# Kernel tuning notes

Measured on AMD Instinct MI355X. Metric: run time of the kernel, lower is better.

Reference implementation:

```python
"""Hybrid diffusion-backbone layer over latent tokens.

Per layer (post-norm, DeepNorm residual scaling, adaLN modulation from SiLU(c)):
  1. first half-step SwiGLU FFN (macaron), residual weight 1/2
  2. parallel head groups reading one modulated input through one combined input projection:
       group A: 2-D neighbourhood attention (min(8,ROWS) x 16 clamped window, learned 2-D relative bias)
                whose latent queries also attend to all context keys in the same softmax
       group B: bidirectional S5 (complex diagonal 64-dim state per 16-channel group, ZOH, associative scan),
                each latent scan starting from its direction's final context state, then GELU + GLU
     outputs concatenated over head groups into one output projection
  3. second half-step SwiGLU FFN (macaron), residual weight 1/2
The context prefix (ctx, modulated by c_ctx) passes through the same weights and reads only context tokens.

Inputs:  x (BATCH, SEQ, D_MODEL), c (BATCH, D_MODEL), ctx (BATCH, CTX_LEN, D_MODEL), c_ctx (D_MODEL,), params.
Output:  latent stream (BATCH, SEQ, D_MODEL).
"""
import math
import jax
import jax.numpy as jnp
from jax import lax

D_MODEL = 1024
BATCH = 8
SEQ = 4096
DEPTH = 1

GRID_W = 64
CTX_LEN = 256
MIX_W = D_MODEL
NA_W = MIX_W // 2
NA_DH = 64
NA_HEADS = NA_W // NA_DH
NA_KR = 8
NA_KC = 16
S5_W = MIX_W - NA_W
S5_CG = 16
S5_G = S5_W // S5_CG
S5_P = 64
D_FF = ((8 * D_MODEL // 3 + 255) // 256) * 256
IN_COLS = 3 * NA_W + S5_W
DN_ALPHA = (2.0 * DEPTH) ** 0.25
DN_BETA = (8.0 * DEPTH) ** -0.25
LN_EPS = 1e-6
DT_MIN = 1e-3
DT_MAX = 1e-1


def layer_norm(x, g, b):
    xf = x.astype(jnp.float32)
    mu = jnp.mean(xf, axis=-1, keepdims=True)
    var = jnp.mean(jnp.square(xf - mu), axis=-1, keepdims=True)
    return ((xf - mu) * lax.rsqrt(var + LN_EPS)).astype(x.dtype) * g + b


def post_norm(stream, update, g, b):
    return layer_norm(DN_ALPHA * stream + update, g, b)


def modulate(h, shift, scale):
    return h * (1 + scale) + shift


def swiglu(h, w_up, w_down):
    a, g = jnp.split(h @ w_up, 2, axis=-1)
    return (jax.nn.silu(g) * a) @ w_down


def neighborhood_attention(q, k, v, k_ctx, v_ctx, rpb):
    B, S, H, Dh = q.shape
    rows = S // GRID_W
    kr = min(NA_KR, rows)
    kc = NA_KC
    n_win = kr * kc
    scale = Dh ** -0.5
    qg = q.reshape(B, rows, GRID_W, H, Dh)
    kg = k.reshape(B, rows, GRID_W, H, Dh)
    vg = v.reshape(B, rows, GRID_W, H, Dh)
    cols = jnp.arange(GRID_W)
    col_start = jnp.clip(cols - kc // 2, 0, GRID_W - kc)
    col_idx = col_start[:, None] + jnp.arange(kc)[None, :]
    col_off = col_idx - cols[:, None] + (NA_KC - 1)
    rpb_c = rpb[:, :, col_off]

    def row_block(r):
        r0 = jnp.clip(r - NA_KR // 2, 0, rows - kr)
        qr = lax.dynamic_index_in_dim(qg, r, axis=1, keepdims=False)
        kb = lax.dynamic_slice_in_dim(kg, r0, kr, axis=1)[:, :, col_idx]
        vb = lax.dynamic_slice_in_dim(vg, r0, kr, axis=1)[:, :, col_idx]
        row_off = r0 + jnp.arange(kr) - r + (NA_KR - 1)
        bias = jnp.transpose(rpb_c[:, row_off], (0, 2, 1, 3))
        s_win = jnp.einsum('bwhd,biwjhd->bhwij', qr, kb) * scale + bias
        s_ctx = jnp.einsum('bwhd,bchd->bhwc', qr, k_ctx) * scale
        s = jnp.concatenate([s_win.reshape(B, H, GRID_W, n_win), s_ctx], axis=-1)
        p = jax.nn.softmax(s.astype(jnp.float32), axis=-1).astype(q.dtype)
        p_win = p[..., :n_win].reshape(B, H, GRID_W, kr, kc)
        return (jnp.einsum('bhwij,biwjhd->bwhd', p_win, vb)
                + jnp.einsum('bhwc,bchd->bwhd', p[..., n_win:], v_ctx))

    o = lax.map(row_block, jnp.arange(rows))
    return jnp.moveaxis(o, 0, 1).reshape(B, S, H * Dh)


def context_attention(q, k, v):
    B, L, H, Dh = q.shape
    s = jnp.einsum('bqhd,bkhd->bhqk', q, k) * (Dh ** -0.5)
    p = jax.nn.softmax(s.astype(jnp.float32), axis=-1).astype(q.dtype)
    return jnp.einsum('bhqk,bkhd->bqhd', p, v).reshape(B, L, H * Dh)


def s5_discretise(a_re, a_im, log_dt, b_re, b_im):
    lam = lax.complex(a_re.astype(jnp.float32), a_im.astype(jnp.float32))
    dt = jnp.exp(log_dt.astype(jnp.float32))[:, None]
    a_bar = jnp.exp(lam * dt)
    b = lax.complex(b_re.astype(jnp.float32), b_im.astype(jnp.float32))
    b_bar = ((a_bar - 1.0) / lam)[..., None] * b
    return a_bar, b_bar


def _linear_combine(left, right):
    a_l, b_l = left
    a_r, b_r = right
    return a_r * a_l, a_r * b_l + b_r


def s5_scan(u, a_bar, b_bar, h0, reverse):
    bu = jnp.einsum('gpc,blgc->blgp', b_bar, u.astype(jnp.complex64))
    if h0 is not None:
        edge = -1 if reverse else 0
        bu = bu.at[:, edge].add(a_bar * h0)
    a_seq = jnp.broadcast_to(a_bar, (1, u.shape[1]) + a_bar.shape)
    _, h = lax.associative_scan(_linear_combine, (a_seq, bu), axis=1, reverse=reverse)
    return h


def s5_readout(c_mat, h):
    return jnp.einsum('gcp,blgp->blgc', c_mat, h).real


def s5_glu(y, w_glu, b_glu):
    g = jax.nn.gelu(y)
    return g * jax.nn.sigmoid(g @ w_glu + b_glu)


def s5_mixer(u, u_c, a_re, a_im, log_dt, b_re, b_im, c_re, c_im, d, w_glu, b_glu, with_ctx_out):
    B, S, _ = u.shape
    L = u_c.shape[1]
    ug = u.reshape(B, S, S5_G, S5_CG)
    ucg = u_c.reshape(B, L, S5_G, S5_CG)
    y = d * ug
    y_c = d * ucg if with_ctx_out else None
    for direction in range(2):
        rev = direction == 1
        a_bar, b_bar = s5_discretise(a_re[direction], a_im[direction], log_dt[direction],
                                     b_re[direction], b_im[direction])
        c_mat = lax.complex(c_re[direction].astype(jnp.float32), c_im[direction].astype(jnp.float32))
        h_ctx = s5_scan(ucg, a_bar, b_bar, None, rev)
        h0 = h_ctx[:, 0] if rev else h_ctx[:, -1]
        h_lat = s5_scan(ug, a_bar, b_bar, h0, rev)
        y = y + s5_readout(c_mat, h_lat).astype(y.dtype)
        if with_ctx_out:
            y_c = y_c + s5_readout(c_mat, h_ctx).astype(y_c.dtype)
    y = s5_glu(y.reshape(B, S, S5_W), w_glu, b_glu)
    y_c = s5_glu(y_c.reshape(B, L, S5_W), w_glu, b_glu) if with_ctx_out else None
    return y, y_c


def parallel_mixer(h, h_c, w_in, rpb, a_re, a_im, log_dt, b_re, b_im, c_re, c_im, d,
                   w_glu, b_glu, w_out, with_ctx_out):
    B, S, _ = h.shape
    L = h_c.shape[1]
    splits = [NA_W, 2 * NA_W, 3 * NA_W]
    q, k, v, u = jnp.split(h @ w_in, splits, axis=-1)
    q_c, k_c, v_c, u_c = jnp.split(h_c @ w_in, splits, axis=-1)

    def heads(t):
        return t.reshape(t.shape[0], t.shape[1], NA_HEADS, NA_DH)

    y_na = neighborhood_attention(heads(q), heads(k), heads(v), heads(k_c), heads(v_c), rpb)
    y_s5, y_s5_c = s5_mixer(u, u_c, a_re, a_im, log_dt, b_re, b_im, c_re, c_im, d,
                            w_glu, b_glu, with_ctx_out)
    y = jnp.concatenate([y_na, y_s5], axis=-1) @ w_out
    if with_ctx_out:
        y_na_c = context_attention(heads(q_c), heads(k_c), heads(v_c))
        y_c = jnp.concatenate([y_na_c, y_s5_c], axis=-1) @ w_out
    else:
        y_c = None
    return y, y_c


def setup_inputs(seed: int = 0) -> dict:
    key = jax.random.key(seed)
    ks = jax.random.split(key, 26)
    f32 = jnp.float32

    def nrm(k, shape, s):
        return jax.random.normal(k, shape, f32) * s

    D = D_MODEL
    return {
        'x': nrm(ks[0], (BATCH, SEQ, D), 1.0),
        'c': nrm(ks[1], (BATCH, D), 1.0),
        'ctx': nrm(ks[2], (BATCH, CTX_LEN, D), 1.0),
        'c_ctx': nrm(ks[3], (D,), 1.0),
        'w_ada': nrm(ks[4], (DEPTH, D, 9 * D), 0.5 * D ** -0.5),
        'b_ada': nrm(ks[5], (DEPTH, 9 * D), 0.02),
        'ln_g': 1.0 + nrm(ks[6], (DEPTH, 3, D), 0.02),
        'ln_b': nrm(ks[7], (DEPTH, 3, D), 0.02),
        'ffn1_w_up': nrm(ks[8], (DEPTH, D, 2 * D_FF), D ** -0.5),
        'ffn1_w_down': nrm(ks[9], (DEPTH, D_FF, D), DN_BETA * D_FF ** -0.5),
        'w_in': nrm(ks[10], (DEPTH, D, IN_COLS), D ** -0.5),
        'na_rpb': nrm(ks[11], (DEPTH, NA_HEADS, 2 * NA_KR - 1, 2 * NA_KC - 1), 0.02),
        's5_a_re': -0.5 + nrm(ks[12], (DEPTH, 2, S5_G, S5_P), 0.01),
        's5_a_im': math.pi * jnp.arange(S5_P, dtype=f32) + nrm(ks[13], (DEPTH, 2, S5_G, S5_P), 0.01),
        's5_log_dt': jax.random.uniform(ks[14], (DEPTH, 2, S5_G), f32, math.log(DT_MIN), math.log(DT_MAX)),
        's5_b_re': nrm(ks[15], (DEPTH, 2, S5_G, S5_P, S5_CG), (2 * S5_CG) ** -0.5),
        's5_b_im': nrm(ks[16], (DEPTH, 2, S5_G, S5_P, S5_CG), (2 * S5_CG) ** -0.5),
        's5_c_re': nrm(ks[17], (DEPTH, 2, S5_G, S5_CG, S5_P), (2 * S5_P) ** -0.5),
        's5_c_im': nrm(ks[18], (DEPTH, 2, S5_G, S5_CG, S5_P), (2 * S5_P) ** -0.5),
        's5_d': nrm(ks[19], (DEPTH, S5_G, S5_CG), 1.0),
        's5_w_glu': nrm(ks[20], (DEPTH, S5_W, S5_W), S5_W ** -0.5),
        's5_b_glu': nrm(ks[21], (DEPTH, S5_W), 0.02),
        'w_out': nrm(ks[22], (DEPTH, MIX_W, D), DN_BETA * MIX_W ** -0.5),
        'ffn2_w_up': nrm(ks[23], (DEPTH, D, 2 * D_FF), D ** -0.5),
        'ffn2_w_down': nrm(ks[24], (DEPTH, D_FF, D), DN_BETA * D_FF ** -0.5),
    }


def reference(x, c, ctx, c_ctx, w_ada, b_ada, ln_g, ln_b, ffn1_w_up, ffn1_w_down, w_in, na_rpb,
              s5_a_re, s5_a_im, s5_log_dt, s5_b_re, s5_b_im, s5_c_re, s5_c_im, s5_d,
              s5_w_glu, s5_b_glu, w_out, ffn2_w_up, ffn2_w_down):
    h_c = ctx
    for layer in range(DEPTH):
        last = layer == DEPTH - 1
        mod = jnp.split((jax.nn.silu(c) @ w_ada[layer] + b_ada[layer])[:, None, :], 9, axis=-1)
        mod_c = jnp.split(jax.nn.silu(c_ctx) @ w_ada[layer] + b_ada[layer], 9, axis=-1)

        x = post_norm(x, 0.5 * mod[2] * swiglu(modulate(x, mod[0], mod[1]), ffn1_w_up[layer], ffn1_w_down[layer]),
                      ln_g[layer, 0], ln_b[layer, 0])
        h_c = post_norm(h_c, 0.5 * mod_c[2] * swiglu(modulate(h_c, mod_c[0], mod_c[1]),
                                                     ffn1_w_up[layer], ffn1_w_down[layer]),
                        ln_g[layer, 0], ln_b[layer, 0])

        y, y_c = parallel_mixer(modulate(x, mod[3], mod[4]), modulate(h_c, mod_c[3], mod_c[4]),
                                w_in[layer], na_rpb[layer], s5_a_re[layer], s5_a_im[layer], s5_log_dt[layer],
                                s5_b_re[layer], s5_b_im[layer], s5_c_re[layer], s5_c_im[layer], s5_d[layer],
                                s5_w_glu[layer], s5_b_glu[layer], w_out[layer], not last)
        x = post_norm(x, mod[5] * y, ln_g[layer, 1], ln_b[layer, 1])

        x = post_norm(x, 0.5 * mod[8] * swiglu(modulate(x, mod[6], mod[7]), ffn2_w_up[layer], ffn2_w_down[layer]),
                      ln_g[layer, 2], ln_b[layer, 2])
        if not last:
            h_c = post_norm(h_c, mod_c[5] * y_c, ln_g[layer, 1], ln_b[layer, 1])
            h_c = post_norm(h_c, 0.5 * mod_c[8] * swiglu(modulate(h_c, mod_c[6], mod_c[7]),
                                                         ffn2_w_up[layer], ffn2_w_down[layer]),
                            ln_g[layer, 2], ln_b[layer, 2])
    return x
```

## Files before the change

kernel.hip:

```cpp
#include <hip/hip_runtime.h>
#include <hip/hip_cooperative_groups.h>
#include <cstdio>
namespace cg = cooperative_groups;

#define LAS __attribute__((address_space(3)))
#define DEVI __device__ __forceinline__
typedef unsigned short bf16_t;
typedef short bf16x8 __attribute__((ext_vector_type(8)));
typedef short s16x4 __attribute__((ext_vector_type(4)));
typedef float f32x4 __attribute__((ext_vector_type(4)));
typedef float f32x2 __attribute__((ext_vector_type(2)));
typedef unsigned u32x4 __attribute__((ext_vector_type(4)));
typedef unsigned u32x2 __attribute__((ext_vector_type(2)));

#ifndef PH_MASK
#define PH_MASK 0x7fff
#endif
#define PH_ON(k) (((PH_MASK) >> (k)) & 1)
#ifndef REP0
#define REP0 1
#endif
#ifndef REP1
#define REP1 1
#endif
#ifndef REP2
#define REP2 1
#endif
#ifndef REP3
#define REP3 1
#endif
#ifndef REP4
#define REP4 1
#endif
#ifndef REP5
#define REP5 1
#endif
#ifndef REP6
#define REP6 1
#endif
#ifndef REP7
#define REP7 1
#endif
#ifndef REP8
#define REP8 1
#endif
#ifndef REP9
#define REP9 1
#endif
#ifndef REP10
#define REP10 1
#endif
#ifndef REP11
#define REP11 1
#endif
#ifndef REP12
#define REP12 1
#endif
#ifndef REP13
#define REP13 1
#endif
#ifndef REP14
#define REP14 1
#endif
#ifndef SYNC_REP
#define SYNC_REP 1
#endif
#ifndef N_LAUNCH_MODE
#define N_LAUNCH_MODE 1
#endif

constexpr int D = 1024, SEQ = 4096, NB = 8, CTXL = 256, DFF = 2816;
constexpr int MLAT = NB * SEQ, MCTX = NB * CTXL, MALL = MLAT + MCTX;
constexpr int UR_ROWS = 1280, UR_LD = 768;
constexpr int NPHASE = 15;
constexpr float ALPHA = 1.189207115002721f;
constexpr float LOG2E = 1.4426950408889634f;
constexpr int LDS_MAIN = 131072, LDS_BYTES = LDS_MAIN + 16;

struct Params {
    const float *x, *c, *ctx, *c_ctx, *w_ada, *b_ada, *ln_g, *ln_b, *w_up1, *w_dn1, *w_in, *rpb;
    const float *a_re, *a_im, *log_dt, *b_re, *b_im, *c_re, *c_im, *s5d, *w_glu, *b_glu, *w_out, *w_up2, *w_dn2;
    float* out;
    float* mod;
    bf16_t *wup1t, *wdn1t, *wint, *wglut, *woutt, *wup2t, *wdn2t;
    float* kt;
    bf16_t* wE;
    bf16_t* wY;
    bf16_t* A;
    float* V;
    bf16_t* hid;
    bf16_t* qkv;
    bf16_t* Ur;
    float* E;
    float* stats;
    unsigned* bar;
    int ph_lo, ph_hi;
};

DEVI unsigned cvt_pk_bf16(float lo, float hi) { unsigned r; asm volatile("v_cvt_pk_bf16_f32 %0, %1, %2" : "=v"(r) : "v"(lo), "v"(hi)); return r; }
DEVI float bf2f(unsigned short b) { return __uint_as_float(((unsigned)b) << 16); }
DEVI float fast_sigmoid(float v) { return __builtin_amdgcn_rcpf(1.0f + __builtin_amdgcn_exp2f(-v * LOG2E)); }
DEVI float gelu_tanh(float v) { const float z = 0.7978845608028654f * (v + 0.044715f * v * v * v); return v * fast_sigmoid(2.0f * z); }

namespace pg8 {
constexpr int BM = 256, BK = 64, HALF = 128, HTB = HALF * BK * 2, STAGE_BYTES = 8 * HTB, NXCD = 8, WGM = 8;
DEVI int lds_byte(int r, int c) { const int st = (r >> 4) * 2 + (c >> 5), rr = r & 15, cc = c & 31, ob = rr * 64 + cc * 2; return st * 1024 + (ob ^ (((ob >> 9) & 1) << 5)); }
DEVI void stage_rc(int b, int& R, int& C) { const int st = b / 1024, sb = b % 1024, swz = sb ^ (((sb >> 9) & 1) << 5); R = (st >> 1) * 16 + swz / 64; C = (st & 1) * 32 + (swz % 64) / 2; }
DEVI int perm32(int rho) { const int n = rho >> 4, i = rho & 15; return 8 * (i >> 2) + 4 * n + (i & 3); }
struct Unit { int pm, pn; };
struct Gemm { const bf16_t* A; const bf16_t* Bt; int lda, ldb, K; };

struct StaticOrder {
    int nM, nN, nwg, G, c;
    DEVI void init(int M, int N, int G_, int c_) { nM = M / BM; nN = N / BM; nwg = nM * nN; G = G_; c = c_; }
    DEVI bool next(int i, Unit& u) const {
        const long L = (long)i * G + c; if (L >= nwg) return false;
        int wgid = (int)L; { const int q = nwg / NXCD, r = nwg % NXCD, xcd = wgid % NXCD, off = wgid / NXCD; wgid = (xcd < r ? xcd * (q + 1) : r * (q + 1) + (xcd - r) * q) + off; }
        const int nig = WGM * nN, gid = wgid / nig, fm = gid * WGM, gsz = (nM - fm) < WGM ? (nM - fm) : WGM;
        u.pm = fm + ((wgid % nig) % gsz); u.pn = (wgid % nig) / gsz; return true;
    }
    DEVI void a_ready(const Unit&) const {}
    DEVI void done(const Unit&) const {}
};
struct GroupOrder {
    int ng, mt, nt, mstride, nstride, G, c;
    DEVI bool next(int i, Unit& u) const {
        const long L = (long)i * G + c; if (L >= (long)ng * mt * nt) return false;
        const int per = mt * nt, g = (int)L / per, rem = (int)L % per;
        u.pm = g * mstride + rem % mt; u.pn = g * nstride + rem / mt; return true;
    }
    DEVI void a_ready(const Unit&) const {}
    DEVI void done(const Unit&) const {}
};

template <class Epi, class Sched>
DEVI void gemm_phase(LAS unsigned char* lds, const Gemm g, const Sched& S, const Epi& E) {
    const int tid = threadIdx.x, wid = __builtin_amdgcn_readfirstlane(tid >> 6), lane = tid & 63, wr = wid >> 2, wc = wid & 3, fr = lane & 15, fq = lane >> 4;
    const int K = g.K, nt = K / BK;
    unsigned voffA[2], voffB[2];
#pragma unroll
    for (int i = 0; i < 2; ++i) { int R, C; stage_rc(tid * 16 + i * 8192, R, C); const int Rb = Epi::PERM ? ((R & ~31) + perm32(R & 31)) : R;
        voffA[i] = (unsigned)(R * g.lda + C) * 2u; voffB[i] = (unsigned)(Rb * g.ldb + C) * 2u; }
    const size_t kstep = (size_t)(BK * 2);
    const size_t hstepA = (size_t)HALF * g.lda * 2, hstepB = (size_t)HALF * g.ldb * 2;
    const size_t tstepA = 2 * hstepA, tstepB = 2 * hstepB;
    const unsigned ldsw = (unsigned)wid * 1024u;
    const int aoff = lds_byte(wr * 64 + fr, fq * 8), boff = lds_byte(wc * 32 + fr, fq * 8);
#define PG8_SA(b, h) (((b) * 2 + (h)) * HTB)
#define PG8_SB(b, h) ((4 + (b) * 2 + (h)) * HTB)
#define PG8_STAGE(bufoff, gbase, voff) do { _Pragma("unroll") for (int _i = 0; _i < 2; ++_i) \
        __builtin_amdgcn_global_load_lds((const unsigned*)((const char*)(gbase) + (voff)[_i]), (LAS unsigned*)(lds + (bufoff) + ldsw + _i * 8192), 16, 0, 0); } while (0)
#define PG8_LDA(dst, b, h) do { _Pragma("unroll") for (int m = 0; m < 4; ++m) _Pragma("unroll") for (int k = 0; k < 2; ++k) dst[m][k] = *(const LAS bf16x8*)(lds + PG8_SA(b, h) + aoff + m * 2048 + k * 1024); } while (0)
#define PG8_LDB(dst, b, h) do { _Pragma("unroll") for (int n = 0; n < 2; ++n) _Pragma("unroll") for (int k = 0; k < 2; ++k) dst[n][k] = *(const LAS bf16x8*)(lds + PG8_SB(b, h) + boff + n * 2048 + k * 1024); } while (0)
#define PG8_MMA(ai, bj, At, Bt) do { __builtin_amdgcn_s_setprio(1); _Pragma("unroll") for (int m = 0; m < 4; ++m) _Pragma("unroll") for (int n = 0; n < 2; ++n) _Pragma("unroll") for (int k = 0; k < 2; ++k) \
        acc[ai][bj][m][n] = __builtin_amdgcn_mfma_f32_16x16x32_bf16(Bt[n][k], At[m][k], acc[ai][bj][m][n], 0, 0, 0); __builtin_amdgcn_s_setprio(0); } while (0)
#define PG8_WAIT_V(n) asm volatile("s_waitcnt vmcnt(" #n ")" ::: "memory")
#define PG8_WAIT_L(n) asm volatile("s_waitcnt lgkmcnt(" #n ")" ::: "memory")
#define PG8_BAR __builtin_amdgcn_s_barrier()
#define PG8_SCHED __builtin_amdgcn_sched_barrier(0)
    Unit cur, nxt; int ui = 0;
    if (!S.next(0, cur)) return;
    f32x4 acc[2][2][4][2];
#pragma unroll
    for (int a = 0; a < 2; ++a)
#pragma unroll
        for (int b = 0; b < 2; ++b)
#pragma unroll
            for (int m = 0; m < 4; ++m)
#pragma unroll
                for (int n = 0; n < 2; ++n) acc[a][b][m][n] = (f32x4){0.f, 0.f, 0.f, 0.f};
    bf16x8 At[4][2], B0[2][2], B1[2][2];
    const char* cA = (const char*)g.A + (size_t)cur.pm * tstepA; const char* cB = (const char*)g.Bt + (size_t)cur.pn * tstepB;
    S.a_ready(cur);
    PG8_STAGE(PG8_SB(0, 0), cB, voffB); PG8_STAGE(PG8_SA(0, 0), cA, voffA); PG8_STAGE(PG8_SB(0, 1), cB + hstepB, voffB); PG8_STAGE(PG8_SA(0, 1), cA + hstepA, voffA);
    if (wr == 1) PG8_BAR;
    PG8_WAIT_V(4); PG8_BAR;
    PG8_STAGE(PG8_SB(1, 0), cB + kstep, voffB); PG8_STAGE(PG8_SA(1, 0), cA + kstep, voffA); PG8_STAGE(PG8_SB(1, 1), cB + hstepB + kstep, voffB);
    PG8_WAIT_V(6); PG8_BAR;
    for (;;) {
        const bool has_next = S.next(ui + 1, nxt);
        const char* nA = has_next ? (const char*)g.A + (size_t)nxt.pm * tstepA : cA; const char* nB = has_next ? (const char*)g.Bt + (size_t)nxt.pn * tstepB : cB;
        for (int t = 0; t < nt; t += 2) {
            const bool last = (t == nt - 2);
            const char* a1 = cA + (size_t)(t + 1) * kstep;
            const char* a2 = last ? nA : cA + (size_t)(t + 2) * kstep; const char* b2 = last ? nB : cB + (size_t)(t + 2) * kstep;
            const char* a3 = a2 + kstep; const char* b3 = b2 + kstep;
            if (last && has_next) S.a_ready(nxt);
            PG8_LDB(B0, 0, 0); PG8_SCHED; PG8_LDA(At, 0, 0); PG8_STAGE(PG8_SA(1, 1), a1 + hstepA, voffA);
            PG8_WAIT_L(8); PG8_BAR; PG8_WAIT_L(0); PG8_MMA(0, 0, At, B0); PG8_BAR; PG8_SCHED;
            PG8_LDB(B1, 0, 1); PG8_STAGE(PG8_SB(0, 0), b2, voffB);
            PG8_BAR; PG8_WAIT_L(0); PG8_MMA(0, 1, At, B1); PG8_BAR;
            PG8_LDA(At, 0, 1); PG8_STAGE(PG8_SA(0, 0), a2, voffA);
            PG8_BAR; PG8_WAIT_L(0); PG8_MMA(1, 0, At, B0); PG8_BAR; PG8_SCHED;
            PG8_STAGE(PG8_SB(0, 1), b2 + hstepB, voffB);
            PG8_WAIT_V(6); PG8_BAR; PG8_MMA(1, 1, At, B1); PG8_BAR;
            PG8_LDB(B0, 1, 0); PG8_SCHED; PG8_LDA(At, 1, 0); PG8_STAGE(PG8_SA(0, 1), a2 + hstepA, voffA);
            PG8_WAIT_L(8); PG8_BAR; PG8_WAIT_L(0); PG8_MMA(0, 0, At, B0); PG8_BAR; PG8_SCHED;
            PG8_LDB(B1, 1, 1); PG8_STAGE(PG8_SB(1, 0), b3, voffB);
            PG8_BAR; PG8_WAIT_L(0); PG8_MMA(0, 1, At, B1); PG8_BAR;
            PG8_LDA(At, 1, 1); PG8_STAGE(PG8_SA(1, 0), a3, voffA);
            PG8_BAR; PG8_WAIT_L(0); PG8_MMA(1, 0, At, B0); PG8_BAR; PG8_SCHED;
            PG8_STAGE(PG8_SB(1, 1), b3 + hstepB, voffB);
            PG8_WAIT_V(6); PG8_BAR; PG8_MMA(1, 1, At, B1); PG8_BAR;
        }
        E(acc, cur, wr, wc, fr, fq); S.done(cur);
        if (!has_next) break;
#pragma unroll
        for (int a = 0; a < 2; ++a)
#pragma unroll
            for (int b = 0; b < 2; ++b)
#pragma unroll
                for (int m = 0; m < 4; ++m)
#pragma unroll
                    for (int n = 0; n < 2; ++n) acc[a][b][m][n] = (f32x4){0.f, 0.f, 0.f, 0.f};
        cur = nxt; cA = nA; cB = nB; ++ui;
    }
    PG8_WAIT_V(0);
    if (wr == 0) PG8_BAR;
    PG8_BAR;
#undef PG8_SA
#undef PG8_SB
#undef PG8_STAGE
#undef PG8_LDA
#undef PG8_LDB
#undef PG8_MMA
#undef PG8_WAIT_V
#undef PG8_WAIT_L
#undef PG8_BAR
#undef PG8_SCHED
}
}

typedef f32x4 AccT[2][2][4][2];

struct EpiSwiglu {
    static constexpr bool PERM = true;
    bf16_t* O;
    DEVI void operator()(const AccT& acc, const pg8::Unit& u, int wr, int wc, int fr, int fq) const {
        const int row0 = u.pm * 256 + wr * 64 + fr, col0 = u.pn * 128 + wc * 32 + 8 * fq;
#pragma unroll
        for (int ai = 0; ai < 2; ++ai)
#pragma unroll
            for (int m = 0; m < 4; ++m) {
                bf16_t* rowp = O + (size_t)(row0 + ai * 128 + m * 16) * DFF + col0;
                float h[8];
#pragma unroll
                for (int n = 0; n < 2; ++n)
#pragma unroll
                    for (int e = 0; e < 4; ++e) { const float a = acc[ai][0][m][n][e], gg = acc[ai][1][m][n][e]; h[n * 4 + e] = a * gg * fast_sigmoid(gg); }
                u32x4 w; w.x = cvt_pk_bf16(h[0], h[1]); w.y = cvt_pk_bf16(h[2], h[3]); w.z = cvt_pk_bf16(h[4], h[5]); w.w = cvt_pk_bf16(h[6], h[7]);
                *(u32x4*)rowp = w;
            }
    }
};
struct EpiResGate {
    static constexpr bool PERM = false;
    const float* resLat; const float* resCtx; float* out; const float* mod; int seg; float gs;
    DEVI void operator()(const AccT& acc, const pg8::Unit& u, int wr, int wc, int fr, int fq) const {
        const int row0 = u.pm * 256 + wr * 64 + fr, col0 = u.pn * 256 + wc * 32 + 4 * fq;
        const bool isctx = u.pm >= (MLAT / 256); const int b = isctx ? 8 : (u.pm >> 4);
        const float* gp = mod + (size_t)b * 9216 + seg * 1024 + col0;
        f32x4 gv[2][2];
#pragma unroll
        for (int bj = 0; bj < 2; ++bj)
#pragma unroll
            for (int n = 0; n < 2; ++n) gv[bj][n] = *(const f32x4*)(gp + bj * 128 + n * 16) * gs;
#pragma unroll
        for (int ai = 0; ai < 2; ++ai)
#pragma unroll
            for (int m = 0; m < 4; ++m) {
                const int r = row0 + ai * 128 + m * 16;
                const float* rp = isctx ? resCtx + (size_t)(r - MLAT) * D + col0 : resLat + (size_t)r * D + col0;
                float* op = out + (size_t)r * D + col0;
#pragma unroll
                for (int bj = 0; bj < 2; ++bj)
#pragma unroll
                    for (int n = 0; n < 2; ++n) { const f32x4 rv = *(const f32x4*)(rp + bj * 128 + n * 16); *(f32x4*)(op + bj * 128 + n * 16) = rv * ALPHA + gv[bj][n] * acc[ai][bj][m][n]; }
            }
    }
};
struct EpiLnResGate {
    static constexpr bool PERM = false;
    float* V; const float* stats; const float* lng; const float* lnb; const float* mod; int seg; float gs;
    DEVI void operator()(const AccT& acc, const pg8::Unit& u, int wr, int wc, int fr, int fq) const {
        const int row0 = u.pm * 256 + wr * 64 + fr, col0 = u.pn * 256 + wc * 32 + 4 * fq;
        const int b = u.pm >> 4;
        const float* gp = mod + (size_t)b * 9216 + seg * 1024 + col0;
        f32x4 gv[2][2], lg[2][2], lb[2][2];
#pragma unroll
        for (int bj = 0; bj < 2; ++bj)
#pragma unroll
            for (int n = 0; n < 2; ++n) { gv[bj][n] = *(const f32x4*)(gp + bj * 128 + n * 16) * gs;
                lg[bj][n] = *(const f32x4*)(lng + col0 + bj * 128 + n * 16) * ALPHA; lb[bj][n] = *(const f32x4*)(lnb + col0 + bj * 128 + n * 16) * ALPHA; }
#pragma unroll
        for (int ai = 0; ai < 2; ++ai)
#pragma unroll
            for (int m = 0; m < 4; ++m) {
                const int r = row0 + ai * 128 + m * 16;
                const f32x2 st = *(const f32x2*)(stats + (size_t)r * 2);
                float* op = V + (size_t)r * D + col0;
#pragma unroll
                for (int bj = 0; bj < 2; ++bj)
#pragma unroll
                    for (int n = 0; n < 2; ++n) { const f32x4 rv = *(const f32x4*)(op + bj * 128 + n * 16);
                        *(f32x4*)(op + bj * 128 + n * 16) = ((rv - st.x) * st.y) * lg[bj][n] + lb[bj][n] + gv[bj][n] * acc[ai][bj][m][n]; }
            }
    }
};
struct EpiQKVU {
    static constexpr bool PERM = true;
    bf16_t* qkv; bf16_t* Ur;
    DEVI void operator()(const AccT& acc, const pg8::Unit& u, int wr, int wc, int fr, int fq) const {
        const int row0 = u.pm * 256 + wr * 64 + fr;
#pragma unroll
        for (int ai = 0; ai < 2; ++ai)
#pragma unroll
            for (int m = 0; m < 4; ++m) {
                const int r = row0 + ai * 128 + m * 16;
#pragma unroll
                for (int bj = 0; bj < 2; ++bj) {
                    const f32x4 v0 = acc[ai][bj][m][0], v1 = acc[ai][bj][m][1];
                    u32x4 w; w.x = cvt_pk_bf16(v0[0], v0[1]); w.y = cvt_pk_bf16(v0[2], v0[3]); w.z = cvt_pk_bf16(v1[0], v1[1]); w.w = cvt_pk_bf16(v1[2], v1[3]);
                    if (u.pn < 6) { *(u32x4*)(qkv + (size_t)r * 1536 + u.pn * 256 + bj * 128 + wc * 32 + 8 * fq) = w; }
                    else {
                        const int ucol = (u.pn - 6) * 256 + bj * 128 + wc * 32 + 8 * fq, g = ucol >> 4, cp = ucol & 15;
                        int R, s;
                        if (r < MLAT) { const int b = r >> 12, t = r & 4095; R = b * 128 + (t >> 5); s = t & 31; }
                        else { const int rc = r - MLAT, b = rc >> 8, t = rc & 255; R = 1024 + b * 8 + (t >> 5); s = t & 31; }
                        *(u32x4*)(Ur + ((size_t)(g * UR_ROWS + R) * UR_LD + s * 16 + cp)) = w;
                    }
                }
            }
    }
};
struct EpiF32 {
    static constexpr bool PERM = false;
    float* C; int ldc;
    DEVI void operator()(const AccT& acc, const pg8::Unit& u, int wr, int wc, int fr, int fq) const {
        const int row0 = u.pm * 256 + wr * 64 + fr, col0 = wc * 32 + 4 * fq;
#pragma unroll
        for (int ai = 0; ai < 2; ++ai)
#pragma unroll
            for (int m = 0; m < 4; ++m) { float* rowp = C + (size_t)(row0 + ai * 128 + m * 16) * ldc + col0;
#pragma unroll
                for (int bj = 0; bj < 2; ++bj)
#pragma unroll
                    for (int n = 0; n < 2; ++n) *(f32x4*)(rowp + bj * 128 + n * 16) = acc[ai][bj][m][n]; }
    }
};
struct EpiS5Y {
    static constexpr bool PERM = true;
    bf16_t* Yg;
    DEVI void operator()(const AccT& acc, const pg8::Unit& u, int wr, int wc, int fr, int fq) const {
        const int g = u.pm / 5, pml = u.pm - g * 5, pnl = u.pn - g * 2;
        const int R0 = pml * 256 + wr * 64 + fr;
#pragma unroll
        for (int ai = 0; ai < 2; ++ai)
#pragma unroll
            for (int m = 0; m < 4; ++m) {
                const int R = R0 + ai * 128 + m * 16, b = R >> 7, k = R & 127;
#pragma unroll
                for (int bj = 0; bj < 2; ++bj) {
                    const int nl = pnl * 256 + bj * 128 + wc * 32 + 8 * fq, j = nl >> 4, cch = nl & 15;
                    float h[8];
#pragma unroll
                    for (int n = 0; n < 2; ++n)
#pragma unroll
                        for (int e = 0; e < 4; ++e) h[n * 4 + e] = gelu_tanh(acc[ai][bj][m][n][e]);
                    u32x4 w; w.x = cvt_pk_bf16(h[0], h[1]); w.y = cvt_pk_bf16(h[2], h[3]); w.z = cvt_pk_bf16(h[4], h[5]); w.w = cvt_pk_bf16(h[6], h[7]);
                    *(u32x4*)(Yg + (size_t)(b * 4096 + k * 32 + j) * 512 + g * 16 + cch) = w;
                }
            }
    }
};
struct EpiGlu {
    static constexpr bool PERM = true;
    const bf16_t* Yg; const float* bglu; bf16_t* Ycat;
    DEVI void operator()(const AccT& acc, const pg8::Unit& u, int wr, int wc, int fr, int fq) const {
        const int row0 = u.pm * 256 + wr * 64 + fr;
#pragma unroll
        for (int bj = 0; bj < 2; ++bj) {
            const int c0 = u.pn * 256 + bj * 128 + wc * 32 + 8 * fq;
            const f32x4 b0 = *(const f32x4*)(bglu + c0), b1 = *(const f32x4*)(bglu + c0 + 4);
#pragma unroll
            for (int ai = 0; ai < 2; ++ai)
#pragma unroll
                for (int m = 0; m < 4; ++m) {
                    const int r = row0 + ai * 128 + m * 16;
                    const u32x4 gw = *(const u32x4*)(Yg + (size_t)r * 512 + c0);
                    const f32x4 v0 = acc[ai][bj][m][0] + b0, v1 = acc[ai][bj][m][1] + b1;
                    float h[8];
                    h[0] = __uint_as_float(gw.x << 16) * fast_sigmoid(v0[0]); h[1] = __uint_as_float(gw.x & 0xffff0000u) * fast_sigmoid(v0[1]);
                    h[2] = __uint_as_float(gw.y << 16) * fast_sigmoid(v0[2]); h[3] = __uint_as_float(gw.y & 0xffff0000u) * fast_sigmoid(v0[3]);
                    h[4] = __uint_as_float(gw.z << 16) * fast_sigmoid(v1[0]); h[5] = __uint_as_float(gw.z & 0xffff0000u) * fast_sigmoid(v1[1]);
                    h[6] = __uint_as_float(gw.w << 16) * fast_sigmoid(v1[2]); h[7] = __uint_as_float(gw.w & 0xffff0000u) * fast_sigmoid(v1[3]);
                    u32x4 w; w.x = cvt_pk_bf16(h[0], h[1]); w.y = cvt_pk_bf16(h[2], h[3]); w.z = cvt_pk_bf16(h[4], h[5]); w.w = cvt_pk_bf16(h[6], h[7]);
                    *(u32x4*)(Ycat + (size_t)r * 1024 + 512 + c0) = w;
                }
        }
    }
};

DEVI void mod_gemv(const Params& p, float* lf) {
    const int tid = threadIdx.x;
    float* sc = lf; float* red = lf + 9 * 1024;
    for (int i = tid; i < 9 * 1024; i += 512) { const int r = i >> 10, k = i & 1023; const float v = r < 8 ? p.c[r * 1024 + k] : p.c_ctx[k]; sc[i] = v / (1.0f + __expf(-v)); }
    __syncthreads();
    for (int item = blockIdx.x; item < 288; item += gridDim.x) {
        const int cl = tid & 31, col = item * 32 + cl, kp = tid >> 5;
        float a0 = 0, a1 = 0, a2 = 0, a3 = 0, a4 = 0, a5 = 0, a6 = 0, a7 = 0, a8 = 0;
        float wv[64];
#pragma unroll
        for (int kk = 0; kk < 64; ++kk) wv[kk] = p.w_ada[(size_t)(kp * 64 + kk) * 9216 + col];
#pragma unroll
        for (int kk = 0; kk < 64; ++kk) { const int k = kp * 64 + kk; const float w = wv[kk];
            a0 += sc[k] * w; a1 += sc[1024 + k] * w; a2 += sc[2048 + k] * w; a3 += sc[3072 + k] * w; a4 += sc[4096 + k] * w;
            a5 += sc[5120 + k] * w; a6 += sc[6144 + k] * w; a7 += sc[7168 + k] * w; a8 += sc[8192 + k] * w; }
        float* rp = red + kp * 288 + cl;
        rp[0] = a0; rp[32] = a1; rp[64] = a2; rp[96] = a3; rp[128] = a4; rp[160] = a5; rp[192] = a6; rp[224] = a7; rp[256] = a8;
        __syncthreads();
        if (tid < 288) { const int r = tid >> 5, cc = tid & 31; float s = 0.f;
#pragma unroll
            for (int q = 0; q < 16; ++q) s += red[q * 288 + r * 32 + cc];
            p.mod[r * 9216 + item * 32 + cc] = s + p.b_ada[item * 32 + cc]; }
        __syncthreads();
    }
}
DEVI void transpose_w(const float* src, bf16_t* dst, int K, int N, bool swz, float* tile  ) {
    const int tid = threadIdx.x, tn = N / 64, tk = K / 64, ntile = tn * tk;
    for (int t0 = blockIdx.x * 4; t0 < ntile; t0 += gridDim.x * 4) {
        f32x4 v[4][2];
#pragma unroll
        for (int q = 0; q < 4; ++q) { const int t = t0 + q; if (t < ntile) {
            const int n0 = (t % tn) * 64, k0 = (t / tn) * 64;
            int sc0 = n0; if (swz) { const int pn = n0 >> 8, i = n0 & 255; sc0 = (i < 128) ? pn * 128 + i : DFF + pn * 128 + (i - 128); }
#pragma unroll
            for (int h = 0; h < 2; ++h) { const int kk = (tid >> 4) + h * 32, c4 = (tid & 15) * 4; v[q][h] = *(const f32x4*)(src + (size_t)(k0 + kk) * N + sc0 + c4); } } }
        __syncthreads();
#pragma unroll
        for (int q = 0; q < 4; ++q) { if (t0 + q < ntile) {
#pragma unroll
            for (int h = 0; h < 2; ++h) { const int kk = (tid >> 4) + h * 32, c4 = (tid & 15) * 4; float* tp = tile + q * 4160 + kk * 65 + c4;
                tp[0] = v[q][h][0]; tp[1] = v[q][h][1]; tp[2] = v[q][h][2]; tp[3] = v[q][h][3]; } } }
        __syncthreads();
#pragma unroll
        for (int q = 0; q < 4; ++q) { const int t = t0 + q; if (t < ntile) {
            const int n0 = (t % tn) * 64, k0 = (t / tn) * 64;
            const int n = tid >> 3, k8 = (tid & 7) * 8;
            float h[8];
#pragma unroll
            for (int e = 0; e < 8; ++e) h[e] = tile[q * 4160 + (k8 + e) * 65 + n];
            u32x4 w; w.x = cvt_pk_bf16(h[0], h[1]); w.y = cvt_pk_bf16(h[2], h[3]); w.z = cvt_pk_bf16(h[4], h[5]); w.w = cvt_pk_bf16(h[6], h[7]);
            *(u32x4*)(dst + (size_t)(n0 + n) * K + k0 + k8) = w; } }
    }
}
DEVI void s5_tables(const Params& p, float* lf) {
    const int tid = threadIdx.x;
    f32x2* pw = (f32x2*)lf;
    f32x2* Cc = pw + 33 * 64;
    f32x2* Bb = Cc + 16 * 64;
    f32x2* cf = Bb + 64 * 16;
    for (int item = blockIdx.x; item < 256; item += gridDim.x) {
        const int dir = item >> 7, g = (item >> 2) & 31, qt = item & 3;
        __syncthreads();
        if (tid < 64) {
            const int pi = (dir * 32 + g) * 64 + tid;
            const float ar = p.a_re[pi], ai = p.a_im[pi], dt = expf(p.log_dt[dir * 32 + g]);
            const float xr = ar * dt, yi = ai * dt; float sn, cs, sh, ch; sincosf(yi, &sn, &cs); sincosf(0.5f * yi, &sh, &ch);
            const float em1 = expm1f(xr), mg = em1 + 1.0f, abr = mg * cs, abi = mg * sn;
            float wr_ = 1.0f, wi_ = 0.0f; pw[tid] = (f32x2){1.0f, 0.0f};
            for (int e = 1; e <= 32; ++e) { const float nr_ = wr_ * abr - wi_ * abi, ni_ = wr_ * abi + wi_ * abr; wr_ = nr_; wi_ = ni_; pw[e * 64 + tid] = (f32x2){wr_, wi_}; }
            const float nr = em1 * cs - 2.0f * sh * sh, ni = mg * sn;
            const float den = 1.0f / (ar * ar + ai * ai);
            cf[tid] = (f32x2){(nr * ar + ni * ai) * den, (ni * ar - nr * ai) * den};
        }
        __syncthreads();
        for (int i = tid; i < 1024; i += 512) {
            { const int pp = i >> 4; const size_t gi = ((size_t)(dir * 32 + g) * 64) * 16 + i; const float br = p.b_re[gi], bi = p.b_im[gi]; const f32x2 f = cf[pp];
              Bb[i] = (f32x2){f.x * br - f.y * bi, f.x * bi + f.y * br}; }
            { const size_t gi = ((size_t)(dir * 32 + g) * 16) * 64 + i; Cc[i] = (f32x2){p.c_re[gi], p.c_im[gi]}; }
        }
        __syncthreads();
        {
            const int cc = tid & 255, c = cc >> 4, cq = cc & 15, tau0 = qt * 8 + (tid >> 8) * 4;
            float s0 = 0.f, s1 = 0.f, s2 = 0.f, s3 = 0.f;
            for (int pp = 0; pp < 64; ++pp) { const f32x2 bb = Bb[pp * 16 + cq], c2 = Cc[c * 64 + pp];
                const float mr = c2.x * bb.x - c2.y * bb.y, mi = c2.x * bb.y + c2.y * bb.x;
                const f32x2 w0 = pw[tau0 * 64 + pp], w1 = pw[(tau0 + 1) * 64 + pp], w2 = pw[(tau0 + 2) * 64 + pp], w3 = pw[(tau0 + 3) * 64 + pp];
                s0 += w0.x * mr - w0.y * mi; s1 += w1.x * mr - w1.y * mi; s2 += w2.x * mr - w2.y * mi; s3 += w3.x * mr - w3.y * mi; }
            float* kp = p.kt + ((size_t)((dir * 32 + g) * 32 + tau0)) * 256 + cc;
            kp[0] = s0; kp[256] = s1; kp[512] = s2; kp[768] = s3;
        }
        for (int idx = tid; idx < 32 * 512; idx += 512) {
            const int n = qt * 32 + (idx >> 9), k = idx & 511, pp = n >> 1, ri = n & 1, sI = k >> 4, cq = k & 15, e = dir == 0 ? 31 - sI : sI;
            const f32x2 w = pw[e * 64 + pp], bb = Bb[pp * 16 + cq];
            const float v = ri == 0 ? (w.x * bb.x - w.y * bb.y) : (w.x * bb.y + w.y * bb.x);
            p.wE[(size_t)(g * 256 + dir * 128 + n) * 512 + k] = (bf16_t)(cvt_pk_bf16(v, 0.f) & 0xffffu);
        }
        for (int idx = tid; idx < 128 * 128; idx += 512) {
            const int nrow = qt * 128 + (idx >> 7), kk = idx & 127, pp = kk >> 1, ri = kk & 1, j = nrow >> 4, c = nrow & 15, e = dir == 0 ? j + 1 : 32 - j;
            const f32x2 w = pw[e * 64 + pp], c2 = Cc[c * 64 + pp];
            const float v = ri == 0 ? (c2.x * w.x - c2.y * w.y) : -(c2.x * w.y + c2.y * w.x);
            p.wY[(size_t)(g * 512 + nrow) * UR_LD + 512 + dir * 128 + kk] = (bf16_t)(cvt_pk_bf16(v, 0.f) & 0xffffu);
        }
    }
}
DEVI void toeplitz_expand(const Params& p) {
    const size_t total = (size_t)32 * 512 * 64;
    for (size_t i = (size_t)blockIdx.x * 512 + threadIdx.x; i < total; i += (size_t)gridDim.x * 512) {
        const int ko = (int)(i & 63), n = (int)((i >> 6) & 511), g = (int)(i >> 15);
        const int j = n >> 4, c = n & 15, s = ko >> 1, c0 = (ko & 1) * 8;
        float h[8];
#pragma unroll
        for (int e = 0; e < 8; ++e) h[e] = 0.f;
        if (s <= j) { const float* kp = p.kt + ((size_t)((0 * 32 + g) * 32 + (j - s))) * 256 + c * 16 + c0;
            const f32x4 v0 = *(const f32x4*)kp, v1 = *(const f32x4*)(kp + 4); h[0] += v0[0]; h[1] += v0[1]; h[2] += v0[2]; h[3] += v0[3]; h[4] += v1[0]; h[5] += v1[1]; h[6] += v1[2]; h[7] += v1[3]; }
        if (s >= j) { const float* kp = p.kt + ((size_t)((1 * 32 + g) * 32 + (s - j))) * 256 + c * 16 + c0;
            const f32x4 v0 = *(const f32x4*)kp, v1 = *(const f32x4*)(kp + 4); h[0] += v0[0]; h[1] += v0[1]; h[2] += v0[2]; h[3] += v0[3]; h[4] += v1[0]; h[5] += v1[1]; h[6] += v1[2]; h[7] += v1[3]; }
        if (s == j) { const float dv = p.s5d[g * 16 + c];
#pragma unroll
            for (int e = 0; e < 8; ++e) if (c0 + e == c) h[e] += dv; }
        u32x4 w; w.x = cvt_pk_bf16(h[0], h[1]); w.y = cvt_pk_bf16(h[2], h[3]); w.z = cvt_pk_bf16(h[4], h[5]); w.w = cvt_pk_bf16(h[6], h[7]);
        *(u32x4*)(p.wY + (size_t)(g * 512 + n) * UR_LD + s * 16 + c0) = w;
    }
}
DEVI void modulate_in(const Params& p) {
    const size_t total = (size_t)MALL * 256, stride = (size_t)gridDim.x * 512;
    for (size_t i0 = (size_t)blockIdx.x * 512 + threadIdx.x; i0 < total; i0 += stride * 8) {
        f32x4 v[8];
#pragma unroll
        for (int q = 0; q < 8; ++q) { const size_t i = i0 + q * stride; if (i < total) { const int r = (int)(i >> 8), c4 = (int)(i & 255) * 4;
            const float* src = r < MLAT ? p.x + (size_t)r * D : p.ctx + (size_t)(r - MLAT) * D; v[q] = *(const f32x4*)(src + c4); } }
#pragma unroll
        for (int q = 0; q < 8; ++q) { const size_t i = i0 + q * stride; if (i < total) { const int r = (int)(i >> 8), c4 = (int)(i & 255) * 4;
            const int b = r < MLAT ? (r >> 12) : 8;
            const f32x4 sh = *(const f32x4*)(p.mod + b * 9216 + c4), sc = *(const f32x4*)(p.mod + b * 9216 + 1024 + c4);
            const f32x4 a = v[q] * (sc + 1.0f) + sh;
            u32x2 w; w.x = cvt_pk_bf16(a[0], a[1]); w.y = cvt_pk_bf16(a[2], a[3]);
            *(u32x2*)(p.A + (size_t)r * D + c4) = w; } }
    }
}
DEVI void ln_phase(const Params& p, int nrows, int lnidx, float* xout, float* stats, bool writeA, int seg) {
    const int tid = threadIdx.x, wid = tid >> 6, lane = tid & 63, W = gridDim.x * 8;
    const float* gp = p.ln_g + lnidx * 1024; const float* bp = p.ln_b + lnidx * 1024;
    f32x4 gv[4], bv[4];
#pragma unroll
    for (int i = 0; i < 4; ++i) { gv[i] = *(const f32x4*)(gp + i * 256 + lane * 4); bv[i] = *(const f32x4*)(bp + i * 256 + lane * 4); }
    for (int row0 = blockIdx.x * 8 + wid; row0 < nrows; row0 += W * 4) {
        f32x4 v[4][4];
#pragma unroll
        for (int j = 0; j < 4; ++j) { const int row = row0 + j * W; if (row < nrows) { const float* vp = p.V + (size_t)row * D;
#pragma unroll
            for (int i = 0; i < 4; ++i) v[j][i] = *(const f32x4*)(vp + i * 256 + lane * 4); } }
#pragma unroll
        for (int j = 0; j < 4; ++j) { const int row = row0 + j * W; if (row < nrows) {
            float s = 0.f;
#pragma unroll
            for (int i = 0; i < 4; ++i) s += (v[j][i][0] + v[j][i][1]) + (v[j][i][2] + v[j][i][3]);
#pragma unroll
            for (int o = 32; o >= 1; o >>= 1) s += __shfl_xor(s, o);
            const float mean = s * (1.0f / 1024.0f);
            float q = 0.f;
#pragma unroll
            for (int i = 0; i < 4; ++i) { const f32x4 d = v[j][i] - mean; q += (d[0] * d[0] + d[1] * d[1]) + (d[2] * d[2] + d[3] * d[3]); }
#pragma unroll
            for (int o = 32; o >= 1; o >>= 1) q += __shfl_xor(q, o);
            const float rstd = rsqrtf(q * (1.0f / 1024.0f) + 1e-6f);
            const int b = row < MLAT ? (row >> 12) : 8;
            const float* mp = p.mod + b * 9216 + seg * 1024;
            if (stats && lane == 0) *(f32x2*)(stats + (size_t)row * 2) = (f32x2){mean, rstd};
#pragma unroll
            for (int i = 0; i < 4; ++i) {
                const int col = i * 256 + lane * 4;
                const f32x4 xn = (v[j][i] - mean) * rstd * gv[i] + bv[i];
                if (xout) *(f32x4*)(xout + (size_t)row * D + col) = xn;
                if (writeA) { const f32x4 sh = *(const f32x4*)(mp + col), sc = *(const f32x4*)(mp + 1024 + col); const f32x4 a = xn * (sc + 1.0f) + sh;
                    u32x2 w; w.x = cvt_pk_bf16(a[0], a[1]); w.y = cvt_pk_bf16(a[2], a[3]); *(u32x2*)(p.A + (size_t)row * D + col) = w; }
            } } }
    }
}

constexpr int NA_PITCH = 288, NA_TILE = 64 * NA_PITCH, NA_BUF = 2 * NA_TILE, NA_RPB_OFF = 2 * NA_BUF;
DEVI void na_tile(const LAS unsigned char* kb, const LAS unsigned char* vb, const bool win, const LAS float* bl, const bf16x8 qf0, const bf16x8 qf1,
                  const int hh, const int fr, const int fq, const int trq, const int trp, const int w, const int cs, const int jlo, const int jhi,
                  float& m_run, float& l_run, f32x4 (&o)[4]) {
    const float SCL = 0.125f * LOG2E;
    f32x4 s[4];
#pragma unroll
    for (int j = 0; j < 4; ++j) {
        const bool act = !win || (j >= jlo && j <= jhi);
        if (act) {
            const LAS unsigned char* ka = kb + (16 * j + fr) * NA_PITCH + (hh * 64 + 8 * fq) * 2;
            const bf16x8 k0 = *(const LAS bf16x8*)ka, k1 = *(const LAS bf16x8*)(ka + 64);
            f32x4 a = (f32x4){0.f, 0.f, 0.f, 0.f};
            a = __builtin_amdgcn_mfma_f32_16x16x32_bf16(k0, qf0, a, 0, 0, 0);
            a = __builtin_amdgcn_mfma_f32_16x16x32_bf16(k1, qf1, a, 0, 0, 0);
            if (win) {
#pragma unroll
                for (int e = 0; e < 4; ++e) { const int kc = 16 * j + 4 * fq + e; const bool valid = (unsigned)(kc - cs) < 16u;
                    const float t = a[e] * SCL + bl[valid ? kc : w]; a[e] = valid ? t : -1e30f; }
            } else a = a * SCL;
            s[j] = a;
        } else s[j] = (f32x4){-1e30f, -1e30f, -1e30f, -1e30f};
    }
    float mx = -1e30f;
#pragma unroll
    for (int j = 0; j < 4; ++j) mx = fmaxf(mx, fmaxf(fmaxf(s[j][0], s[j][1]), fmaxf(s[j][2], s[j][3])));
    mx = fmaxf(mx, __shfl_xor(mx, 16)); mx = fmaxf(mx, __shfl_xor(mx, 32));
    const float mn = fmaxf(m_run, mx), al = __builtin_amdgcn_exp2f(m_run - mn); m_run = mn;
    float ps = 0.f;
#pragma unroll
    for (int j = 0; j < 4; ++j) {
        const bool act = !win || (j >= jlo && j <= jhi);
        if (act) {
#pragma unroll
            for (int e = 0; e < 4; ++e) { const float pe = __builtin_amdgcn_exp2f(s[j][e] - mn); s[j][e] = pe; ps += pe; }
        } else s[j] = (f32x4){0.f, 0.f, 0.f, 0.f};
    }
    ps += __shfl_xor(ps, 16); ps += __shfl_xor(ps, 32);
    l_run = l_run * al + ps;
#pragma unroll
    for (int c = 0; c < 4; ++c) o[c] = o[c] * al;
#pragma unroll
    for (int kk = 0; kk < 2; ++kk) {
        const bool act = !win || (kk == 0 ? jlo <= 1 : jhi >= 2);
        if (act) {
            u32x4 pw; pw.x = cvt_pk_bf16(s[2 * kk][0], s[2 * kk][1]); pw.y = cvt_pk_bf16(s[2 * kk][2], s[2 * kk][3]);
            pw.z = cvt_pk_bf16(s[2 * kk + 1][0], s[2 * kk + 1][1]); pw.w = cvt_pk_bf16(s[2 * kk + 1][2], s[2 * kk + 1][3]);
            const bf16x8 pf = __builtin_bit_cast(bf16x8, pw);
#pragma unroll
            for (int c = 0; c < 4; ++c) {
                const LAS unsigned char* va = vb + (32 * kk + 4 * fq + trq) * NA_PITCH + (hh * 64 + 16 * c + 4 * trp) * 2;
                const s16x4 v0 = __builtin_bit_cast(s16x4, __builtin_amdgcn_ds_read_tr16_b64_v4i16((LAS s16x4*)va));
                const s16x4 v1 = __builtin_bit_cast(s16x4, __builtin_amdgcn_ds_read_tr16_b64_v4i16((LAS s16x4*)(va + 16 * NA_PITCH)));
                const bf16x8 vf = (bf16x8){v0[0], v0[1], v0[2], v0[3], v1[0], v1[1], v1[2], v1[3]};
                o[c] = __builtin_amdgcn_mfma_f32_16x16x32_bf16(vf, pf, o[c], 0, 0, 0);
            }
        }
    }
}
DEVI void na_phase(const Params& p, LAS unsigned char* lds) {
    const int tid = threadIdx.x, wid = __builtin_amdgcn_readfirstlane(tid >> 6), lane = tid & 63, fr = lane & 15, fq = lane >> 4;
    const int hh = wid >> 2, qb = wid & 3;
    const int jlo = qb <= 1 ? 0 : qb - 1, jhi = qb >= 2 ? 3 : qb + 1;
    LAS float* rpbL = (LAS float*)(lds + NA_RPB_OFF);
    const int skey = tid >> 3, sch = (tid & 7) * 2;
    const int trq = (lane & 15) >> 2, trp = lane & 3;
    const int w = qb * 16 + fr, cs = min(max(w - 8, 0), 48);
    for (int it = blockIdx.x; it < 2048; it += gridDim.x) {
        int r, hp, b;
        if (gridDim.x == 256) { const int c = it & 255, xcd = c & 7; b = it >> 8; hp = xcd & 3; r = (xcd >> 2) * 32 + (c >> 3); }
        else { r = it & 63; hp = (it >> 6) & 3; b = it >> 8; }
        const int r0 = min(max(r - 4, 0), 56);
        __syncthreads();
        for (int i = tid; i < 930; i += 512) rpbL[i] = p.rpb[hp * 930 + i] * LOG2E;
        const bf16_t* qrow = p.qkv + (size_t)(b * 4096 + r * 64 + qb * 16 + fr) * 1536 + (hp * 2 + hh) * 64 + fq * 8;
        const bf16x8 qf0 = *(const bf16x8*)qrow, qf1 = *(const bf16x8*)(qrow + 32);
        u32x4 ka0, ka1, va0, va1, kb0, kb1, vb0, vb1;
#define NA_LOAD(i_, K0, K1, V0, V1) do { const int tok_ = (i_) < 8 ? b * 4096 + (r0 + (i_)) * 64 + skey : MLAT + b * 256 + ((i_) - 8) * 64 + skey; \
        const bf16_t* kp_ = p.qkv + (size_t)tok_ * 1536 + 512 + hp * 128 + sch * 8; \
        K0 = *(const u32x4*)kp_; K1 = *(const u32x4*)(kp_ + 8); V0 = *(const u32x4*)(kp_ + 512); V1 = *(const u32x4*)(kp_ + 520); } while (0)
#define NA_STORE(buf_, K0, K1, V0, V1) do { LAS unsigned char* d_ = lds + (buf_) * NA_BUF + skey * NA_PITCH + sch * 16; \
        *(LAS u32x4*)d_ = K0; *(LAS u32x4*)(d_ + 16) = K1; *(LAS u32x4*)(d_ + NA_TILE) = V0; *(LAS u32x4*)(d_ + NA_TILE + 16) = V1; } while (0)
        NA_LOAD(0, ka0, ka1, va0, va1); NA_LOAD(1, kb0, kb1, vb0, vb1);
        NA_STORE(0, ka0, ka1, va0, va1);
        __syncthreads();
        float m_run = -1e30f, l_run = 0.f;
        f32x4 o[4];
#pragma unroll
        for (int c = 0; c < 4; ++c) o[c] = (f32x4){0.f, 0.f, 0.f, 0.f};
        for (int i = 0; i < 12; i += 2) {
            if (i + 2 < 12) NA_LOAD(i + 2, ka0, ka1, va0, va1);
            na_tile(lds, lds + NA_TILE, i < 8, rpbL + hh * 465 + (r0 + i - r + 7) * 31 - w + 15, qf0, qf1, hh, fr, fq, trq, trp, w, cs, jlo, jhi, m_run, l_run, o);
            NA_STORE(1, kb0, kb1, vb0, vb1);
            __syncthreads();
            if (i + 3 < 12) NA_LOAD(i + 3, kb0, kb1, vb0, vb1);
            na_tile(lds + NA_BUF, lds + NA_BUF + NA_TILE, i + 1 < 8, rpbL + hh * 465 + (r0 + i + 1 - r + 7) * 31 - w + 15, qf0, qf1, hh, fr, fq, trq, trp, w, cs, jlo, jhi, m_run, l_run, o);
            if (i + 2 < 12) NA_STORE(0, ka0, ka1, va0, va1);
            __syncthreads();
        }
#undef NA_LOAD
#undef NA_STORE
        const float inv = 1.0f / l_run;
        bf16_t* op = p.A + (size_t)(b * 4096 + r * 64 + qb * 16 + fr) * 1024 + (hp * 2 + hh) * 64 + 4 * fq;
#pragma unroll
        for (int c = 0; c < 4; ++c) { u32x2 w2; w2.x = cvt_pk_bf16(o[c][0] * inv, o[c][1] * inv); w2.y = cvt_pk_bf16(o[c][2] * inv, o[c][3] * inv); *(u32x2*)(op + 16 * c) = w2; }
    }
}

DEVI void s5_scan(const Params& p) {
    const int tid = threadIdx.x, wid = tid >> 6, lane = tid & 63;
    for (int w = wid * gridDim.x + blockIdx.x; w < 512; w += 8 * gridDim.x) {
        const int b = w >> 6, dir = (w >> 5) & 1, g = w & 31, pp = lane;
        const int pi = (dir * 32 + g) * 64 + pp;
        const float dt = expf(p.log_dt[dir * 32 + g]), xr = p.a_re[pi] * dt * 32.0f, yi = p.a_im[pi] * dt * 32.0f;
        float sn, cs; sincosf(yi, &sn, &cs); const float mg = expf(xr), ar = mg * cs, ai = mg * sn;
        const float* Eb = p.E + (size_t)g * UR_ROWS * 256 + dir * 128 + pp * 2;
        bf16_t* Ub = p.Ur + (size_t)g * UR_ROWS * UR_LD + 512 + dir * 128 + pp * 2;
        float hr = 0.f, hi = 0.f;
        for (int q = 0; q < 8; ++q) { const int kc = dir == 0 ? q : 7 - q; const f32x2 e = *(const f32x2*)(Eb + (size_t)(1024 + b * 8 + kc) * 256);
            const float nr = ar * hr - ai * hi + e.x, ni = ar * hi + ai * hr + e.y; hr = nr; hi = ni; }
        for (int q0 = 0; q0 < 128; q0 += 8) {
            f32x2 ev[8];
#pragma unroll
            for (int u = 0; u < 8; ++u) { const int k = dir == 0 ? q0 + u : 127 - (q0 + u); ev[u] = *(const f32x2*)(Eb + (size_t)(b * 128 + k) * 256); }
#pragma unroll
            for (int u = 0; u < 8; ++u) { const int k = dir == 0 ? q0 + u : 127 - (q0 + u);
                *(unsigned*)(Ub + (size_t)(b * 128 + k) * UR_LD) = cvt_pk_bf16(hr, hi);
                const float nr = ar * hr - ai * hi + ev[u].x, ni = ar * hi + ai * hr + ev[u].y; hr = nr; hi = ni; }
        }
    }
}


#define XB_TMO      128
#define XB_XCNT(j)  (256  + 64 * (j))
#define XB_XSUB(j)  (1280 + 64 * (j))
#define XB_XGEN(j)  (2304 + 64 * (j))
#define XB_TOP      3328
#define XB_TOPGEN   3392
#define XCD_BAR_WORDS 3456
#define XB_SPIN_CAP (1u << 22)
DEVI unsigned xb_ld(unsigned* p)              { return __hip_atomic_load(p, __ATOMIC_RELAXED, __HIP_MEMORY_SCOPE_AGENT); }
DEVI unsigned xb_add(unsigned* p, unsigned v) { return __hip_atomic_fetch_add(p, v, __ATOMIC_RELAXED, __HIP_MEMORY_SCOPE_AGENT); }
DEVI unsigned xb_xcc_id() { return (unsigned)__builtin_amdgcn_s_getreg((3 << 11) | 20) & 0xFu; }
#define XB_SPIN(cond, bar) do { unsigned _sp = 0; while (cond) { __builtin_amdgcn_s_sleep(1); \
    if ((++_sp & 255u) == 0u) { if (xb_ld(&(bar)[XB_TMO])) break; if (_sp > XB_SPIN_CAP) { atomicAdd(&(bar)[XB_TMO], 1u); break; } } } } while (0)
struct XcdBarrier { unsigned* bar; unsigned x; volatile LAS unsigned* st; };
DEVI XcdBarrier xcd_barrier_post(unsigned* bar, volatile LAS unsigned* st) {
    XcdBarrier b; b.bar = bar; b.x = xb_xcc_id(); b.st = st;
    if (threadIdx.x == 0) (void)xb_add(&bar[XB_XCNT(b.x)], 1u);
    return b;
}
DEVI void xcd_barrier_complete(unsigned* bar, unsigned x, unsigned& nloc, unsigned& nx) {
    const unsigned G = gridDim.x * gridDim.y * gridDim.z;
    unsigned sum, cnt, mine, sp = 0u;
    for (;;) {
        sum = 0u; cnt = 0u; mine = 0u;
#pragma unroll
        for (unsigned j = 0; j < 16; ++j) { const unsigned c = xb_ld(&bar[XB_XCNT(j)]); sum += c; cnt += (c > 0u) ? 1u : 0u; mine = (j == x) ? c : mine; }
        if (sum == G) break;
        __builtin_amdgcn_s_sleep(1);
        if ((++sp & 255u) == 0u) { if (xb_ld(&bar[XB_TMO])) break; if (sp > XB_SPIN_CAP) { atomicAdd(&bar[XB_TMO], 1u); break; } }
    }
    nloc = mine > 0u ? mine : 1u; nx = cnt > 0u ? cnt : 1u;
}
DEVI void xcd_barrier(const XcdBarrier& b) {
    asm volatile("s_waitcnt vmcnt(0)" ::: "memory");
    __syncthreads();
    if (threadIdx.x == 0) {
        unsigned* bar = b.bar;
        __builtin_amdgcn_s_waitcnt(0);
        unsigned nloc = b.st[0], nx = b.st[1];
        if (nloc == 0u) { xcd_barrier_complete(bar, b.x, nloc, nx); b.st[0] = nloc; b.st[1] = nx; }
        const unsigned old = xb_add(&bar[XB_XSUB(b.x)], 1u);
        const unsigned gen = old / nloc;
        if (old + 1u == (gen + 1u) * nloc) {
            __builtin_amdgcn_fence(__ATOMIC_RELEASE, "agent");
            asm volatile("s_waitcnt vmcnt(0)" ::: "memory");
            const unsigned og = xb_add(&bar[XB_TOP], 1u);
            const unsigned tg = og / nx;
            if (og + 1u == (tg + 1u) * nx) xb_add(&bar[XB_TOPGEN], 1u);
            else XB_SPIN(xb_ld(&bar[XB_TOPGEN]) == tg, bar);
            __builtin_amdgcn_fence(__ATOMIC_ACQUIRE, "agent");
            xb_add(&bar[XB_XGEN(b.x)], 1u);
            asm volatile("s_waitcnt vmcnt(0)" ::: "memory");
        } else {
            XB_SPIN(xb_ld(&bar[XB_XGEN(b.x)]) == gen, bar);
            __builtin_amdgcn_fence(__ATOMIC_ACQUIRE, "agent");
            asm volatile("s_waitcnt vmcnt(0)" ::: "memory");
        }
    }
    __syncthreads();
}

__global__ void __launch_bounds__(512, 2) mega(Params p) {
    extern __shared__ __attribute__((aligned(16))) unsigned char smem[];
    cg::grid_group grid = cg::this_grid();
    LAS unsigned char* lds = (LAS unsigned char*)smem;
    float* lf = (float*)smem;
    const int G = gridDim.x, cid = blockIdx.x;
    const int lo = p.ph_lo, hi = p.ph_hi;
    volatile LAS unsigned* xst = (volatile LAS unsigned*)(lds + LDS_MAIN);
    if (threadIdx.x < 4) xst[threadIdx.x] = 0u;
    __syncthreads();
    XcdBarrier xb; xb.bar = p.bar; xb.x = 0; xb.st = xst;
    if (hi - lo > 1) xb = xcd_barrier_post(p.bar, xst);
    if (lo < 0) grid.sync();
#define IN(k) (PH_ON(k) && lo <= (k) && (k) < hi)
#define SEAM(k) do { if (lo <= (k) && (k) + 1 < hi) { for (int sr_ = 0; sr_ < SYNC_REP; ++sr_) { xcd_barrier(xb); } } } while (0)
        if (IN(0)) for (int rep_ = 0; rep_ < REP0; ++rep_) {
            mod_gemv(p, lf);
            s5_tables(p, lf);
            transpose_w(p.w_up1, p.wup1t, D, 2 * DFF, true, lf);
            transpose_w(p.w_dn1, p.wdn1t, DFF, D, false, lf);
            transpose_w(p.w_in, p.wint, D, 2048, false, lf);
            transpose_w(p.w_glu, p.wglut, 512, 512, false, lf);
            transpose_w(p.w_out, p.woutt, D, D, false, lf);
            transpose_w(p.w_up2, p.wup2t, D, 2 * DFF, true, lf);
            transpose_w(p.w_dn2, p.wdn2t, DFF, D, false, lf);
        }
        SEAM(0);
        if (IN(1)) for (int rep_ = 0; rep_ < REP1; ++rep_) { modulate_in(p); toeplitz_expand(p); }
        SEAM(1);
        if (IN(2)) for (int rep_ = 0; rep_ < REP2; ++rep_) { pg8::Gemm g{p.A, p.wup1t, D, D, D}; pg8::StaticOrder S; S.init(MALL, 2 * DFF, G, cid); EpiSwiglu E{p.hid}; pg8::gemm_phase(lds, g, S, E); }
        SEAM(2);
        if (IN(3)) for (int rep_ = 0; rep_ < REP3; ++rep_) { pg8::Gemm g{p.hid, p.wdn1t, DFF, DFF, DFF}; pg8::StaticOrder S; S.init(MALL, D, G, cid); EpiResGate E{p.x, p.ctx, p.V, p.mod, 2, 0.5f}; pg8::gemm_phase(lds, g, S, E); }
        SEAM(3);
        if (IN(4)) for (int rep_ = 0; rep_ < REP4; ++rep_) ln_phase(p, MALL, 0, nullptr, p.stats, true, 3);
        SEAM(4);
        if (IN(5)) for (int rep_ = 0; rep_ < REP5; ++rep_) { pg8::Gemm g{p.A, p.wint, D, D, D}; pg8::StaticOrder S; S.init(MALL, 2048, G, cid); EpiQKVU E{p.qkv, p.Ur}; pg8::gemm_phase(lds, g, S, E); }
        SEAM(5);
        if (IN(6)) {
            { pg8::Gemm g{p.Ur, p.wE, UR_LD, 512, 512}; pg8::GroupOrder S{32, 5, 1, 5, 1, G, cid}; EpiF32 E{p.E, 256}; pg8::gemm_phase(lds, g, S, E); }
            for (int rep_ = 0; rep_ < REP6; ++rep_) na_phase(p, lds);
        }
        SEAM(6);
        if (IN(7)) for (int rep_ = 0; rep_ < REP7; ++rep_) s5_scan(p);
        SEAM(7);
        if (IN(8)) for (int rep_ = 0; rep_ < REP8; ++rep_) { pg8::Gemm g{p.Ur, p.wY, UR_LD, UR_LD, UR_LD}; pg8::GroupOrder S{32, 4, 2, 5, 2, G, cid}; EpiS5Y E{p.qkv}; pg8::gemm_phase(lds, g, S, E); }
        SEAM(8);
        if (IN(9)) for (int rep_ = 0; rep_ < REP9; ++rep_) { pg8::Gemm g{p.qkv, p.wglut, 512, 512, 512}; pg8::StaticOrder S; S.init(MLAT, 512, G, cid); EpiGlu E{p.qkv, p.b_glu, p.A}; pg8::gemm_phase(lds, g, S, E); }
        SEAM(9);
        if (IN(10)) { pg8::Gemm g{p.A, p.woutt, D, D, D}; pg8::StaticOrder S; S.init(MLAT, D, G, cid); EpiLnResGate E{p.V, p.stats, p.ln_g, p.ln_b, p.mod, 5, 1.0f}; pg8::gemm_phase(lds, g, S, E); }
        SEAM(10);
        if (IN(11)) for (int rep_ = 0; rep_ < REP11; ++rep_) ln_phase(p, MLAT, 1, nullptr, p.stats, true, 6);
        SEAM(11);
        if (IN(12)) for (int rep_ = 0; rep_ < REP12; ++rep_) { pg8::Gemm g{p.A, p.wup2t, D, D, D}; pg8::StaticOrder S; S.init(MLAT, 2 * DFF, G, cid); EpiSwiglu E{p.hid}; pg8::gemm_phase(lds, g, S, E); }
        SEAM(12);
        if (IN(13)) { pg8::Gemm g{p.hid, p.wdn2t, DFF, DFF, DFF}; pg8::StaticOrder S; S.init(MLAT, D, G, cid); EpiLnResGate E{p.V, p.stats, p.ln_g + 1024, p.ln_b + 1024, p.mod, 8, 0.5f}; pg8::gemm_phase(lds, g, S, E); }
        SEAM(13);
        if (IN(14)) for (int rep_ = 0; rep_ < REP14; ++rep_) ln_phase(p, MLAT, 2, p.out, nullptr, false, 0);
}

extern "C" void kernel_launch(void* const* d_in, const int* in_sizes, int n_in, void* d_out, int out_size, void* d_ws, size_t ws_size, hipStream_t stream) {
    static int grid_blocks = 0;
    if (!grid_blocks) {
        int dev = 0, cus = 0, per_cu = 0;
        hipGetDevice(&dev);
        hipDeviceGetAttribute(&cus, hipDeviceAttributeMultiprocessorCount, dev);
        hipFuncSetAttribute((const void*)mega, hipFuncAttributeMaxDynamicSharedMemorySize, LDS_BYTES);
        hipOccupancyMaxActiveBlocksPerMultiprocessor(&per_cu, (const void*)mega, 512, LDS_BYTES);
        if (per_cu < 1) { fprintf(stderr, "occupancy query reports %d blocks per CU\n", per_cu); per_cu = 1; }
        grid_blocks = cus * 1;
    }
    Params p{};
    const float* const* in = (const float* const*)d_in;
    p.x = in[0]; p.c = in[1]; p.ctx = in[2]; p.c_ctx = in[3]; p.w_ada = in[4]; p.b_ada = in[5]; p.ln_g = in[6]; p.ln_b = in[7];
    p.w_up1 = in[8]; p.w_dn1 = in[9]; p.w_in = in[10]; p.rpb = in[11]; p.a_re = in[12]; p.a_im = in[13]; p.log_dt = in[14];
    p.b_re = in[15]; p.b_im = in[16]; p.c_re = in[17]; p.c_im = in[18]; p.s5d = in[19]; p.w_glu = in[20]; p.b_glu = in[21];
    p.w_out = in[22]; p.w_up2 = in[23]; p.w_dn2 = in[24];
    p.out = (float*)d_out;
    unsigned char* ws = (unsigned char*)d_ws; size_t off = 0;
    auto take = [&](size_t bytes) { unsigned char* r = ws + off; off += (bytes + 255) & ~(size_t)255; return r; };
    p.bar = (unsigned*)take((size_t)XCD_BAR_WORDS * 4);
    p.mod = (float*)take((size_t)9 * 9216 * 4);
    p.stats = (float*)take((size_t)MALL * 2 * 4);
    p.wup1t = (bf16_t*)take((size_t)2 * DFF * D * 2); p.wdn1t = (bf16_t*)take((size_t)D * DFF * 2); p.wint = (bf16_t*)take((size_t)2048 * D * 2);
    p.wglut = (bf16_t*)take((size_t)512 * 512 * 2); p.woutt = (bf16_t*)take((size_t)D * D * 2);
    p.wup2t = (bf16_t*)take((size_t)2 * DFF * D * 2); p.wdn2t = (bf16_t*)take((size_t)D * DFF * 2);
    p.kt = (float*)take((size_t)2 * 32 * 32 * 256 * 4);
    p.wE = (bf16_t*)take((size_t)32 * 256 * 512 * 2);
    p.wY = (bf16_t*)take((size_t)32 * 512 * UR_LD * 2);
    p.A = (bf16_t*)take((size_t)MALL * D * 2);
    p.V = (float*)take((size_t)MALL * D * 4);
    p.hid = (bf16_t*)(ws + off);
    p.qkv = p.hid;
    p.Ur = (bf16_t*)((unsigned char*)p.qkv + (size_t)MALL * 1536 * 2);
    p.E = (float*)((unsigned char*)p.Ur + (size_t)32 * UR_ROWS * UR_LD * 2);
    const size_t endA = off + (size_t)MALL * DFF * 2, endB = (size_t)((unsigned char*)p.E - ws) + (size_t)32 * UR_ROWS * 256 * 4;
    if ((endA > endB ? endA : endB) > ws_size) { fprintf(stderr, "workspace too small: need %zu have %zu\n", endA > endB ? endA : endB, ws_size); return; }
#if N_LAUNCH_MODE == 1
    p.ph_lo = 0; p.ph_hi = NPHASE;
    if (hipMemsetAsync(p.bar, 0, (size_t)XCD_BAR_WORDS * 4, stream) != hipSuccess) { fprintf(stderr, "memset of barrier words failed\n"); return; }
    { void* args[] = {&p}; hipError_t e = hipLaunchCooperativeKernel((void*)mega, dim3(grid_blocks), dim3(512), args, LDS_BYTES, stream);
      if (e != hipSuccess) fprintf(stderr, "cooperative launch failed: %s (grid %d)\n", hipGetErrorString(e), grid_blocks); }
#else
    for (int ph = 0; ph < NPHASE; ++ph) {
        p.ph_lo = ph; p.ph_hi = ph + 1;
        void* args[] = {&p}; hipError_t e = hipLaunchCooperativeKernel((void*)mega, dim3(grid_blocks), dim3(512), args, LDS_BYTES, stream);
        if (e != hipSuccess) { fprintf(stderr, "cooperative launch failed: %s (grid %d, phase %d)\n", hipGetErrorString(e), grid_blocks, ph); break; }
    }
#endif
}
```

Before: 2.008 ms.

## Overlap context down-proj with latent LN, prefetch epilogues, flatten transposes, specialise NA tiles

Splits the first FFN down-projection so that latent rows run first. The context rows' GEMM then runs on a subset of workgroups concurrently with the latent LayerNorm on the rest, adding a phase for the context LN. Epilogues for residual-gate, LN-residual and GLU now prefetch their global loads into registers ahead of use. Weight transposes are flattened into a single work queue, and toeplitz expansion and modulation batch their loads. The neighbourhood-attention tile is templated on window vs context, with a reworked column range and a deferred row-sum reduction. This adds register pressure and one extra grid sync.

```diff
diff --git a/kernel.hip b/kernel.hip
--- a/kernel.hip
+++ b/kernel.hip
@@ -14,7 +14,7 @@
 typedef unsigned u32x2 __attribute__((ext_vector_type(2)));
 
 #ifndef PH_MASK
-#define PH_MASK 0x7fff
+#define PH_MASK 0xffff
 #endif
 #define PH_ON(k) (((PH_MASK) >> (k)) & 1)
 #ifndef REP0
@@ -62,6 +62,9 @@
 #ifndef REP14
 #define REP14 1
 #endif
+#ifndef REP15
+#define REP15 1
+#endif
 #ifndef SYNC_REP
 #define SYNC_REP 1
 #endif
@@ -72,7 +75,7 @@
 constexpr int D = 1024, SEQ = 4096, NB = 8, CTXL = 256, DFF = 2816;
 constexpr int MLAT = NB * SEQ, MCTX = NB * CTXL, MALL = MLAT + MCTX;
 constexpr int UR_ROWS = 1280, UR_LD = 768;
-constexpr int NPHASE = 15;
+constexpr int NPHASE = 16;
 constexpr float ALPHA = 1.189207115002721f;
 constexpr float LOG2E = 1.4426950408889634f;
 constexpr int LDS_MAIN = 131072, LDS_BYTES = LDS_MAIN + 16;
@@ -123,11 +126,11 @@
     DEVI void done(const Unit&) const {}
 };
 struct GroupOrder {
-    int ng, mt, nt, mstride, nstride, G, c;
+    int ng, mt, nt, mstride, nstride, G, c, pm0;
     DEVI bool next(int i, Unit& u) const {
         const long L = (long)i * G + c; if (L >= (long)ng * mt * nt) return false;
         const int per = mt * nt, g = (int)L / per, rem = (int)L % per;
-        u.pm = g * mstride + rem % mt; u.pn = g * nstride + rem / mt; return true;
+        u.pm = pm0 + g * mstride + rem % mt; u.pn = g * nstride + rem / mt; return true;
     }
     DEVI void a_ready(const Unit&) const {}
     DEVI void done(const Unit&) const {}
@@ -260,23 +263,23 @@
         const int row0 = u.pm * 256 + wr * 64 + fr, col0 = u.pn * 256 + wc * 32 + 4 * fq;
         const bool isctx = u.pm >= (MLAT / 256); const int b = isctx ? 8 : (u.pm >> 4);
         const float* gp = mod + (size_t)b * 9216 + seg * 1024 + col0;
-        f32x4 gv[2][2];
-#pragma unroll
-        for (int bj = 0; bj < 2; ++bj)
-#pragma unroll
-            for (int n = 0; n < 2; ++n) gv[bj][n] = *(const f32x4*)(gp + bj * 128 + n * 16) * gs;
-#pragma unroll
-        for (int ai = 0; ai < 2; ++ai)
-#pragma unroll
-            for (int m = 0; m < 4; ++m) {
-                const int r = row0 + ai * 128 + m * 16;
-                const float* rp = isctx ? resCtx + (size_t)(r - MLAT) * D + col0 : resLat + (size_t)r * D + col0;
-                float* op = out + (size_t)r * D + col0;
-#pragma unroll
-                for (int bj = 0; bj < 2; ++bj)
-#pragma unroll
-                    for (int n = 0; n < 2; ++n) { const f32x4 rv = *(const f32x4*)(rp + bj * 128 + n * 16); *(f32x4*)(op + bj * 128 + n * 16) = rv * ALPHA + gv[bj][n] * acc[ai][bj][m][n]; }
-            }
+        const float* rbase = (isctx ? resCtx + (size_t)(row0 - MLAT) * D : resLat + (size_t)row0 * D) + col0;
+        float* obase = out + (size_t)row0 * D + col0;
+        f32x4 cur[8], nxt[8];
+#pragma unroll
+        for (int q = 0; q < 8; ++q) cur[q] = *(const f32x4*)(rbase + (size_t)((q >> 2) * 128 + (q & 3) * 16) * D);
+#pragma unroll
+        for (int cgi = 0; cgi < 4; ++cgi) {
+            const int bj = cgi >> 1, n = cgi & 1, co = bj * 128 + n * 16;
+            if (cgi < 3) { const int co2 = ((cgi + 1) >> 1) * 128 + ((cgi + 1) & 1) * 16;
+#pragma unroll
+                for (int q = 0; q < 8; ++q) nxt[q] = *(const f32x4*)(rbase + (size_t)((q >> 2) * 128 + (q & 3) * 16) * D + co2); }
+            const f32x4 gvv = *(const f32x4*)(gp + co) * gs;
+#pragma unroll
+            for (int q = 0; q < 8; ++q) *(f32x4*)(obase + (size_t)((q >> 2) * 128 + (q & 3) * 16) * D + co) = cur[q] * ALPHA + gvv * acc[q >> 2][bj][q & 3][n];
+#pragma unroll
+            for (int q = 0; q < 8; ++q) cur[q] = nxt[q];
+        }
     }
 };
 struct EpiLnResGate {
@@ -286,25 +289,23 @@
         const int row0 = u.pm * 256 + wr * 64 + fr, col0 = u.pn * 256 + wc * 32 + 4 * fq;
         const int b = u.pm >> 4;
         const float* gp = mod + (size_t)b * 9216 + seg * 1024 + col0;
-        f32x4 gv[2][2], lg[2][2], lb[2][2];
-#pragma unroll
-        for (int bj = 0; bj < 2; ++bj)
-#pragma unroll
-            for (int n = 0; n < 2; ++n) { gv[bj][n] = *(const f32x4*)(gp + bj * 128 + n * 16) * gs;
-                lg[bj][n] = *(const f32x4*)(lng + col0 + bj * 128 + n * 16) * ALPHA; lb[bj][n] = *(const f32x4*)(lnb + col0 + bj * 128 + n * 16) * ALPHA; }
-#pragma unroll
-        for (int ai = 0; ai < 2; ++ai)
-#pragma unroll
-            for (int m = 0; m < 4; ++m) {
-                const int r = row0 + ai * 128 + m * 16;
-                const f32x2 st = *(const f32x2*)(stats + (size_t)r * 2);
-                float* op = V + (size_t)r * D + col0;
-#pragma unroll
-                for (int bj = 0; bj < 2; ++bj)
-#pragma unroll
-                    for (int n = 0; n < 2; ++n) { const f32x4 rv = *(const f32x4*)(op + bj * 128 + n * 16);
-                        *(f32x4*)(op + bj * 128 + n * 16) = ((rv - st.x) * st.y) * lg[bj][n] + lb[bj][n] + gv[bj][n] * acc[ai][bj][m][n]; }
-            }
+        float* vbase = V + (size_t)row0 * D + col0;
+        f32x2 st[8];
+        f32x4 cur[8], nxt[8];
+#pragma unroll
+        for (int q = 0; q < 8; ++q) { st[q] = *(const f32x2*)(stats + (size_t)(row0 + (q >> 2) * 128 + (q & 3) * 16) * 2); cur[q] = *(const f32x4*)(vbase + (size_t)((q >> 2) * 128 + (q & 3) * 16) * D); }
+#pragma unroll
+        for (int cgi = 0; cgi < 4; ++cgi) {
+            const int bj = cgi >> 1, n = cgi & 1, co = bj * 128 + n * 16;
+            if (cgi < 3) { const int co2 = ((cgi + 1) >> 1) * 128 + ((cgi + 1) & 1) * 16;
+#pragma unroll
+                for (int q = 0; q < 8; ++q) nxt[q] = *(const f32x4*)(vbase + (size_t)((q >> 2) * 128 + (q & 3) * 16) * D + co2); }
+            const f32x4 gvv = *(const f32x4*)(gp + co) * gs, lg = *(const f32x4*)(lng + col0 + co) * ALPHA, lb = *(const f32x4*)(lnb + col0 + co) * ALPHA;
+#pragma unroll
+            for (int q = 0; q < 8; ++q) *(f32x4*)(vbase + (size_t)((q >> 2) * 128 + (q & 3) * 16) * D + co) = ((cur[q] - st[q].x) * st[q].y) * lg + lb + gvv * acc[q >> 2][bj][q & 3][n];
+#pragma unroll
+            for (int q = 0; q < 8; ++q) cur[q] = nxt[q];
+        }
     }
 };
 struct EpiQKVU {
@@ -377,26 +378,29 @@
     static constexpr bool PERM = true;
     const bf16_t* Yg; const float* bglu; bf16_t* Ycat;
     DEVI void operator()(const AccT& acc, const pg8::Unit& u, int wr, int wc, int fr, int fq) const {
-        const int row0 = u.pm * 256 + wr * 64 + fr;
+        const int row0 = u.pm * 256 + wr * 64 + fr, cbase = u.pn * 256 + wc * 32 + 8 * fq;
+        u32x4 gw[2][8];
+#pragma unroll
+        for (int bj = 0; bj < 2; ++bj)
+#pragma unroll
+            for (int q = 0; q < 8; ++q) gw[bj][q] = *(const u32x4*)(Yg + (size_t)(row0 + (q >> 2) * 128 + (q & 3) * 16) * 512 + cbase + bj * 128);
 #pragma unroll
         for (int bj = 0; bj < 2; ++bj) {
-            const int c0 = u.pn * 256 + bj * 128 + wc * 32 + 8 * fq;
+            const int c0 = cbase + bj * 128;
             const f32x4 b0 = *(const f32x4*)(bglu + c0), b1 = *(const f32x4*)(bglu + c0 + 4);
 #pragma unroll
-            for (int ai = 0; ai < 2; ++ai)
-#pragma unroll
-                for (int m = 0; m < 4; ++m) {
-                    const int r = row0 + ai * 128 + m * 16;
-                    const u32x4 gw = *(const u32x4*)(Yg + (size_t)r * 512 + c0);
-                    const f32x4 v0 = acc[ai][bj][m][0] + b0, v1 = acc[ai][bj][m][1] + b1;
-                    float h[8];
-                    h[0] = __uint_as_float(gw.x << 16) * fast_sigmoid(v0[0]); h[1] = __uint_as_float(gw.x & 0xffff0000u) * fast_sigmoid(v0[1]);
-                    h[2] = __uint_as_float(gw.y << 16) * fast_sigmoid(v0[2]); h[3] = __uint_as_float(gw.y & 0xffff0000u) * fast_sigmoid(v0[3]);
-                    h[4] = __uint_as_float(gw.z << 16) * fast_sigmoid(v1[0]); h[5] = __uint_as_float(gw.z & 0xffff0000u) * fast_sigmoid(v1[1]);
-                    h[6] = __uint_as_float(gw.w << 16) * fast_sigmoid(v1[2]); h[7] = __uint_as_float(gw.w & 0xffff0000u) * fast_sigmoid(v1[3]);
-                    u32x4 w; w.x = cvt_pk_bf16(h[0], h[1]); w.y = cvt_pk_bf16(h[2], h[3]); w.z = cvt_pk_bf16(h[4], h[5]); w.w = cvt_pk_bf16(h[6], h[7]);
-                    *(u32x4*)(Ycat + (size_t)r * 1024 + 512 + c0) = w;
-                }
+            for (int q = 0; q < 8; ++q) {
+                const int ai = q >> 2, m = q & 3, r = row0 + ai * 128 + m * 16;
+                const u32x4 g4 = gw[bj][q];
+                const f32x4 v0 = acc[ai][bj][m][0] + b0, v1 = acc[ai][bj][m][1] + b1;
+                float h[8];
+                h[0] = __uint_as_float(g4.x << 16) * fast_sigmoid(v0[0]); h[1] = __uint_as_float(g4.x & 0xffff0000u) * fast_sigmoid(v0[1]);
+                h[2] = __uint_as_float(g4.y << 16) * fast_sigmoid(v0[2]); h[3] = __uint_as_float(g4.y & 0xffff0000u) * fast_sigmoid(v0[3]);
+                h[4] = __uint_as_float(g4.z << 16) * fast_sigmoid(v1[0]); h[5] = __uint_as_float(g4.z & 0xffff0000u) * fast_sigmoid(v1[1]);
+                h[6] = __uint_as_float(g4.w << 16) * fast_sigmoid(v1[2]); h[7] = __uint_as_float(g4.w & 0xffff0000u) * fast_sigmoid(v1[3]);
+                u32x4 w; w.x = cvt_pk_bf16(h[0], h[1]); w.y = cvt_pk_bf16(h[2], h[3]); w.z = cvt_pk_bf16(h[4], h[5]); w.w = cvt_pk_bf16(h[6], h[7]);
+                *(u32x4*)(Ycat + (size_t)r * 1024 + 512 + c0) = w;
+            }
         }
     }
 };
@@ -426,9 +430,9 @@
         __syncthreads();
     }
 }
-DEVI void transpose_w(const float* src, bf16_t* dst, int K, int N, bool swz, float* tile  ) {
+DEVI void transpose_quad(const float* src, bf16_t* dst, int K, int N, bool swz, float* tile  , int t0) {
     const int tid = threadIdx.x, tn = N / 64, tk = K / 64, ntile = tn * tk;
-    for (int t0 = blockIdx.x * 4; t0 < ntile; t0 += gridDim.x * 4) {
+    {
         f32x4 v[4][2];
 #pragma unroll
         for (int q = 0; q < 4; ++q) { const int t = t0 + q; if (t < ntile) {
@@ -452,6 +456,19 @@
             for (int e = 0; e < 8; ++e) h[e] = tile[q * 4160 + (k8 + e) * 65 + n];
             u32x4 w; w.x = cvt_pk_bf16(h[0], h[1]); w.y = cvt_pk_bf16(h[2], h[3]); w.z = cvt_pk_bf16(h[4], h[5]); w.w = cvt_pk_bf16(h[6], h[7]);
             *(u32x4*)(dst + (size_t)(n0 + n) * K + k0 + k8) = w; } }
+    }
+}
+DEVI void transpose_all(const Params& p, float* tile) {
+    for (int qi = blockIdx.x; qi < 1264; qi += gridDim.x) {
+        const float* src; bf16_t* dst; int K, N, base; bool swz = false;
+        if (qi < 352)       { src = p.w_up1; dst = p.wup1t; K = D;   N = 2 * DFF; base = 0;    swz = true; }
+        else if (qi < 528)  { src = p.w_dn1; dst = p.wdn1t; K = DFF; N = D;       base = 352; }
+        else if (qi < 656)  { src = p.w_in;  dst = p.wint;  K = D;   N = 2048;    base = 528; }
+        else if (qi < 672)  { src = p.w_glu; dst = p.wglut; K = 512; N = 512;     base = 656; }
+        else if (qi < 736)  { src = p.w_out; dst = p.woutt; K = D;   N = D;       base = 672; }
+        else if (qi < 1088) { src = p.w_up2; dst = p.wup2t; K = D;   N = 2 * DFF; base = 736;  swz = true; }
+        else                { src = p.w_dn2; dst = p.wdn2t; K = DFF; N = D;       base = 1088; }
+        transpose_quad(src, dst, K, N, swz, tile, (qi - base) * 4);
     }
 }
 DEVI void s5_tables(const Params& p, float* lf) {
@@ -506,54 +523,62 @@
     }
 }
 DEVI void toeplitz_expand(const Params& p) {
-    const size_t total = (size_t)32 * 512 * 64;
-    for (size_t i = (size_t)blockIdx.x * 512 + threadIdx.x; i < total; i += (size_t)gridDim.x * 512) {
-        const int ko = (int)(i & 63), n = (int)((i >> 6) & 511), g = (int)(i >> 15);
-        const int j = n >> 4, c = n & 15, s = ko >> 1, c0 = (ko & 1) * 8;
-        float h[8];
-#pragma unroll
-        for (int e = 0; e < 8; ++e) h[e] = 0.f;
-        if (s <= j) { const float* kp = p.kt + ((size_t)((0 * 32 + g) * 32 + (j - s))) * 256 + c * 16 + c0;
-            const f32x4 v0 = *(const f32x4*)kp, v1 = *(const f32x4*)(kp + 4); h[0] += v0[0]; h[1] += v0[1]; h[2] += v0[2]; h[3] += v0[3]; h[4] += v1[0]; h[5] += v1[1]; h[6] += v1[2]; h[7] += v1[3]; }
-        if (s >= j) { const float* kp = p.kt + ((size_t)((1 * 32 + g) * 32 + (s - j))) * 256 + c * 16 + c0;
-            const f32x4 v0 = *(const f32x4*)kp, v1 = *(const f32x4*)(kp + 4); h[0] += v0[0]; h[1] += v0[1]; h[2] += v0[2]; h[3] += v0[3]; h[4] += v1[0]; h[5] += v1[1]; h[6] += v1[2]; h[7] += v1[3]; }
-        if (s == j) { const float dv = p.s5d[g * 16 + c];
-#pragma unroll
-            for (int e = 0; e < 8; ++e) if (c0 + e == c) h[e] += dv; }
-        u32x4 w; w.x = cvt_pk_bf16(h[0], h[1]); w.y = cvt_pk_bf16(h[2], h[3]); w.z = cvt_pk_bf16(h[4], h[5]); w.w = cvt_pk_bf16(h[6], h[7]);
-        *(u32x4*)(p.wY + (size_t)(g * 512 + n) * UR_LD + s * 16 + c0) = w;
+    const size_t total = (size_t)32 * 512 * 64, stride = (size_t)gridDim.x * 512;
+    for (size_t i0 = (size_t)blockIdx.x * 512 + threadIdx.x; i0 < total; i0 += stride * 4) {
+        f32x4 f0[4], f1[4], b0[4], b1[4]; float dv[4];
+#pragma unroll
+        for (int q = 0; q < 4; ++q) { const size_t i = i0 + q * stride;
+            f0[q] = (f32x4){0.f, 0.f, 0.f, 0.f}; f1[q] = f0[q]; b0[q] = f0[q]; b1[q] = f0[q]; dv[q] = 0.f;
+            if (i < total) { const int ko = (int)(i & 63), n = (int)((i >> 6) & 511), g = (int)(i >> 15);
+                const int j = n >> 4, c = n & 15, sI = ko >> 1, c0 = (ko & 1) * 8;
+                if (sI <= j) { const float* kp = p.kt + ((size_t)((0 * 32 + g) * 32 + (j - sI))) * 256 + c * 16 + c0; f0[q] = *(const f32x4*)kp; f1[q] = *(const f32x4*)(kp + 4); }
+                if (sI >= j) { const float* kp = p.kt + ((size_t)((1 * 32 + g) * 32 + (sI - j))) * 256 + c * 16 + c0; b0[q] = *(const f32x4*)kp; b1[q] = *(const f32x4*)(kp + 4); }
+                if (sI == j) dv[q] = p.s5d[g * 16 + c]; } }
+#pragma unroll
+        for (int q = 0; q < 4; ++q) { const size_t i = i0 + q * stride;
+            if (i < total) { const int ko = (int)(i & 63), n = (int)((i >> 6) & 511), g = (int)(i >> 15);
+                const int c = n & 15, sI = ko >> 1, c0 = (ko & 1) * 8;
+                float h[8];
+#pragma unroll
+                for (int e = 0; e < 4; ++e) { h[e] = f0[q][e] + b0[q][e]; h[4 + e] = f1[q][e] + b1[q][e]; }
+#pragma unroll
+                for (int e = 0; e < 8; ++e) if (c0 + e == c) h[e] += dv[q];
+                u32x4 w; w.x = cvt_pk_bf16(h[0], h[1]); w.y = cvt_pk_bf16(h[2], h[3]); w.z = cvt_pk_bf16(h[4], h[5]); w.w = cvt_pk_bf16(h[6], h[7]);
+                *(u32x4*)(p.wY + (size_t)(g * 512 + n) * UR_LD + sI * 16 + c0) = w; } }
     }
 }
 DEVI void modulate_in(const Params& p) {
     const size_t total = (size_t)MALL * 256, stride = (size_t)gridDim.x * 512;
     for (size_t i0 = (size_t)blockIdx.x * 512 + threadIdx.x; i0 < total; i0 += stride * 8) {
-        f32x4 v[8];
+        f32x4 v[8], sh[8], sc[8];
 #pragma unroll
         for (int q = 0; q < 8; ++q) { const size_t i = i0 + q * stride; if (i < total) { const int r = (int)(i >> 8), c4 = (int)(i & 255) * 4;
-            const float* src = r < MLAT ? p.x + (size_t)r * D : p.ctx + (size_t)(r - MLAT) * D; v[q] = *(const f32x4*)(src + c4); } }
+            const float* src = r < MLAT ? p.x + (size_t)r * D : p.ctx + (size_t)(r - MLAT) * D; v[q] = *(const f32x4*)(src + c4);
+            const int b = r < MLAT ? (r >> 12) : 8;
+            sh[q] = *(const f32x4*)(p.mod + b * 9216 + c4); sc[q] = *(const f32x4*)(p.mod + b * 9216 + 1024 + c4); } }
 #pragma unroll
         for (int q = 0; q < 8; ++q) { const size_t i = i0 + q * stride; if (i < total) { const int r = (int)(i >> 8), c4 = (int)(i & 255) * 4;
-            const int b = r < MLAT ? (r >> 12) : 8;
-            const f32x4 sh = *(const f32x4*)(p.mod + b * 9216 + c4), sc = *(const f32x4*)(p.mod + b * 9216 + 1024 + c4);
-            const f32x4 a = v[q] * (sc + 1.0f) + sh;
+            const f32x4 a = v[q] * (sc[q] + 1.0f) + sh[q];
             u32x2 w; w.x = cvt_pk_bf16(a[0], a[1]); w.y = cvt_pk_bf16(a[2], a[3]);
             *(u32x2*)(p.A + (size_t)r * D + c4) = w; } }
     }
 }
-DEVI void ln_phase(const Params& p, int nrows, int lnidx, float* xout, float* stats, bool writeA, int seg) {
-    const int tid = threadIdx.x, wid = tid >> 6, lane = tid & 63, W = gridDim.x * 8;
+DEVI void ln_phase(const Params& p, int rbeg, int rend, int bidx, int nblk, int lnidx, float* xout, float* stats, bool writeA, int seg) {
+    const int tid = threadIdx.x, wid = tid >> 6, lane = tid & 63;
     const float* gp = p.ln_g + lnidx * 1024; const float* bp = p.ln_b + lnidx * 1024;
-    f32x4 gv[4], bv[4];
-#pragma unroll
-    for (int i = 0; i < 4; ++i) { gv[i] = *(const f32x4*)(gp + i * 256 + lane * 4); bv[i] = *(const f32x4*)(bp + i * 256 + lane * 4); }
-    for (int row0 = blockIdx.x * 8 + wid; row0 < nrows; row0 += W * 4) {
+    f32x4 gv[4], bv[4], shv[4], scv[4];
+#pragma unroll
+    for (int i = 0; i < 4; ++i) { gv[i] = *(const f32x4*)(gp + i * 256 + lane * 4); bv[i] = *(const f32x4*)(bp + i * 256 + lane * 4); shv[i] = gv[i]; scv[i] = gv[i]; }
+    int bcur = -1;
+    const int chunk = (rend - rbeg + nblk - 1) / nblk, cbeg = rbeg + bidx * chunk, cend = min(cbeg + chunk, rend);
+    for (int row0 = cbeg + wid; row0 < cend; row0 += 32) {
         f32x4 v[4][4];
 #pragma unroll
-        for (int j = 0; j < 4; ++j) { const int row = row0 + j * W; if (row < nrows) { const float* vp = p.V + (size_t)row * D;
+        for (int j = 0; j < 4; ++j) { const int row = row0 + j * 8; if (row < cend) { const float* vp = p.V + (size_t)row * D;
 #pragma unroll
             for (int i = 0; i < 4; ++i) v[j][i] = *(const f32x4*)(vp + i * 256 + lane * 4); } }
 #pragma unroll
-        for (int j = 0; j < 4; ++j) { const int row = row0 + j * W; if (row < nrows) {
+        for (int j = 0; j < 4; ++j) { const int row = row0 + j * 8; if (row < cend) {
             float s = 0.f;
 #pragma unroll
             for (int i = 0; i < 4; ++i) s += (v[j][i][0] + v[j][i][1]) + (v[j][i][2] + v[j][i][3]);
@@ -567,82 +592,80 @@
             for (int o = 32; o >= 1; o >>= 1) q += __shfl_xor(q, o);
             const float rstd = rsqrtf(q * (1.0f / 1024.0f) + 1e-6f);
             const int b = row < MLAT ? (row >> 12) : 8;
-            const float* mp = p.mod + b * 9216 + seg * 1024;
+            if (writeA && b != bcur) { bcur = b; const float* mp = p.mod + b * 9216 + seg * 1024;
+#pragma unroll
+                for (int i = 0; i < 4; ++i) { shv[i] = *(const f32x4*)(mp + i * 256 + lane * 4); scv[i] = *(const f32x4*)(mp + 1024 + i * 256 + lane * 4) + 1.0f; } }
             if (stats && lane == 0) *(f32x2*)(stats + (size_t)row * 2) = (f32x2){mean, rstd};
 #pragma unroll
             for (int i = 0; i < 4; ++i) {
                 const int col = i * 256 + lane * 4;
                 const f32x4 xn = (v[j][i] - mean) * rstd * gv[i] + bv[i];
                 if (xout) *(f32x4*)(xout + (size_t)row * D + col) = xn;
-                if (writeA) { const f32x4 sh = *(const f32x4*)(mp + col), sc = *(const f32x4*)(mp + 1024 + col); const f32x4 a = xn * (sc + 1.0f) + sh;
+                if (writeA) { const f32x4 a = xn * scv[i] + shv[i];
                     u32x2 w; w.x = cvt_pk_bf16(a[0], a[1]); w.y = cvt_pk_bf16(a[2], a[3]); *(u32x2*)(p.A + (size_t)row * D + col) = w; }
             } } }
     }
 }
 
+DEVI float xmax16(float x) { auto rr = __builtin_amdgcn_permlane16_swap(__float_as_uint(x), __float_as_uint(x), false, false); return fmaxf(__uint_as_float(rr[0]), __uint_as_float(rr[1])); }
+DEVI float xmax32(float x) { auto rr = __builtin_amdgcn_permlane32_swap(__float_as_uint(x), __float_as_uint(x), false, false); return fmaxf(__uint_as_float(rr[0]), __uint_as_float(rr[1])); }
+DEVI float xsum16(float x) { auto rr = __builtin_amdgcn_permlane16_swap(__float_as_uint(x), __float_as_uint(x), false, false); return __uint_as_float(rr[0]) + __uint_as_float(rr[1]); }
+DEVI float xsum32(float x) { auto rr = __builtin_amdgcn_permlane32_swap(__float_as_uint(x), __float_as_uint(x), false, false); return __uint_as_float(rr[0]) + __uint_as_float(rr[1]); }
 constexpr int NA_PITCH = 288, NA_TILE = 64 * NA_PITCH, NA_BUF = 2 * NA_TILE, NA_RPB_OFF = 2 * NA_BUF;
-DEVI void na_tile(const LAS unsigned char* kb, const LAS unsigned char* vb, const bool win, const LAS float* bl, const bf16x8 qf0, const bf16x8 qf1,
-                  const int hh, const int fr, const int fq, const int trq, const int trp, const int w, const int cs, const int jlo, const int jhi,
+template <bool WIN>
+DEVI void na_tile(const LAS unsigned char* kb, const LAS unsigned char* vb, const LAS float* bl, const bf16x8 qf0, const bf16x8 qf1,
+                  const int hh, const int fr, const int fq, const int trq, const int trp, const int w, const int cs, const int kc0,
                   float& m_run, float& l_run, f32x4 (&o)[4]) {
     const float SCL = 0.125f * LOG2E;
-    f32x4 s[4];
-#pragma unroll
-    for (int j = 0; j < 4; ++j) {
-        const bool act = !win || (j >= jlo && j <= jhi);
-        if (act) {
-            const LAS unsigned char* ka = kb + (16 * j + fr) * NA_PITCH + (hh * 64 + 8 * fq) * 2;
-            const bf16x8 k0 = *(const LAS bf16x8*)ka, k1 = *(const LAS bf16x8*)(ka + 64);
-            f32x4 a = (f32x4){0.f, 0.f, 0.f, 0.f};
-            a = __builtin_amdgcn_mfma_f32_16x16x32_bf16(k0, qf0, a, 0, 0, 0);
-            a = __builtin_amdgcn_mfma_f32_16x16x32_bf16(k1, qf1, a, 0, 0, 0);
-            if (win) {
-#pragma unroll
-                for (int e = 0; e < 4; ++e) { const int kc = 16 * j + 4 * fq + e; const bool valid = (unsigned)(kc - cs) < 16u;
-                    const float t = a[e] * SCL + bl[valid ? kc : w]; a[e] = valid ? t : -1e30f; }
-            } else a = a * SCL;
-            s[j] = a;
-        } else s[j] = (f32x4){-1e30f, -1e30f, -1e30f, -1e30f};
+    constexpr int NJ = WIN ? 2 : 4;
+    const int k0 = WIN ? kc0 : 0;
+    f32x4 s[NJ];
+#pragma unroll
+    for (int j = 0; j < NJ; ++j) {
+        const LAS unsigned char* ka = kb + (k0 + 16 * j + fr) * NA_PITCH + (hh * 64 + 8 * fq) * 2;
+        const bf16x8 k0v = *(const LAS bf16x8*)ka, k1v = *(const LAS bf16x8*)(ka + 64);
+        f32x4 a = (f32x4){0.f, 0.f, 0.f, 0.f};
+        a = __builtin_amdgcn_mfma_f32_16x16x32_bf16(k0v, qf0, a, 0, 0, 0);
+        a = __builtin_amdgcn_mfma_f32_16x16x32_bf16(k1v, qf1, a, 0, 0, 0);
+        if (WIN) {
+#pragma unroll
+            for (int e = 0; e < 4; ++e) { const int kc = k0 + 16 * j + 4 * fq + e; const bool valid = (unsigned)(kc - cs) < 16u;
+                const float t = a[e] * SCL + bl[valid ? kc : w]; a[e] = valid ? t : -1e30f; }
+        } else a = a * SCL;
+        s[j] = a;
     }
     float mx = -1e30f;
 #pragma unroll
-    for (int j = 0; j < 4; ++j) mx = fmaxf(mx, fmaxf(fmaxf(s[j][0], s[j][1]), fmaxf(s[j][2], s[j][3])));
-    mx = fmaxf(mx, __shfl_xor(mx, 16)); mx = fmaxf(mx, __shfl_xor(mx, 32));
+    for (int j = 0; j < NJ; ++j) mx = fmaxf(mx, fmaxf(fmaxf(s[j][0], s[j][1]), fmaxf(s[j][2], s[j][3])));
+    mx = xmax16(mx); mx = xmax32(mx);
     const float mn = fmaxf(m_run, mx), al = __builtin_amdgcn_exp2f(m_run - mn); m_run = mn;
     float ps = 0.f;
 #pragma unroll
-    for (int j = 0; j < 4; ++j) {
-        const bool act = !win || (j >= jlo && j <= jhi);
-        if (act) {
-#pragma unroll
-            for (int e = 0; e < 4; ++e) { const float pe = __builtin_amdgcn_exp2f(s[j][e] - mn); s[j][e] = pe; ps += pe; }
-        } else s[j] = (f32x4){0.f, 0.f, 0.f, 0.f};
-    }
-    ps += __shfl_xor(ps, 16); ps += __shfl_xor(ps, 32);
+    for (int j = 0; j < NJ; ++j)
+#pragma unroll
+        for (int e = 0; e < 4; ++e) { const float pe = __builtin_amdgcn_exp2f(s[j][e] - mn); s[j][e] = pe; ps += pe; }
     l_run = l_run * al + ps;
 #pragma unroll
     for (int c = 0; c < 4; ++c) o[c] = o[c] * al;
 #pragma unroll
-    for (int kk = 0; kk < 2; ++kk) {
-        const bool act = !win || (kk == 0 ? jlo <= 1 : jhi >= 2);
-        if (act) {
-            u32x4 pw; pw.x = cvt_pk_bf16(s[2 * kk][0], s[2 * kk][1]); pw.y = cvt_pk_bf16(s[2 * kk][2], s[2 * kk][3]);
-            pw.z = cvt_pk_bf16(s[2 * kk + 1][0], s[2 * kk + 1][1]); pw.w = cvt_pk_bf16(s[2 * kk + 1][2], s[2 * kk + 1][3]);
-            const bf16x8 pf = __builtin_bit_cast(bf16x8, pw);
-#pragma unroll
-            for (int c = 0; c < 4; ++c) {
-                const LAS unsigned char* va = vb + (32 * kk + 4 * fq + trq) * NA_PITCH + (hh * 64 + 16 * c + 4 * trp) * 2;
-                const s16x4 v0 = __builtin_bit_cast(s16x4, __builtin_amdgcn_ds_read_tr16_b64_v4i16((LAS s16x4*)va));
-                const s16x4 v1 = __builtin_bit_cast(s16x4, __builtin_amdgcn_ds_read_tr16_b64_v4i16((LAS s16x4*)(va + 16 * NA_PITCH)));
-                const bf16x8 vf = (bf16x8){v0[0], v0[1], v0[2], v0[3], v1[0], v1[1], v1[2], v1[3]};
-                o[c] = __builtin_amdgcn_mfma_f32_16x16x32_bf16(vf, pf, o[c], 0, 0, 0);
-            }
+    for (int kk = 0; kk < NJ / 2; ++kk) {
+        u32x4 pw; pw.x = cvt_pk_bf16(s[2 * kk][0], s[2 * kk][1]); pw.y = cvt_pk_bf16(s[2 * kk][2], s[2 * kk][3]);
+        pw.z = cvt_pk_bf16(s[2 * kk + 1][0], s[2 * kk + 1][1]); pw.w = cvt_pk_bf16(s[2 * kk + 1][2], s[2 * kk + 1][3]);
+        const bf16x8 pf = __builtin_bit_cast(bf16x8, pw);
+#pragma unroll
+        for (int c = 0; c < 4; ++c) {
+            const LAS unsigned char* va = vb + (k0 + 32 * kk + 4 * fq + trq) * NA_PITCH + (hh * 64 + 16 * c + 4 * trp) * 2;
+            const s16x4 v0 = __builtin_bit_cast(s16x4, __builtin_amdgcn_ds_read_tr16_b64_v4i16((LAS s16x4*)va));
+            const s16x4 v1 = __builtin_bit_cast(s16x4, __builtin_amdgcn_ds_read_tr16_b64_v4i16((LAS s16x4*)(va + 16 * NA_PITCH)));
+            const bf16x8 vf = (bf16x8){v0[0], v0[1], v0[2], v0[3], v1[0], v1[1], v1[2], v1[3]};
+            o[c] = __builtin_amdgcn_mfma_f32_16x16x32_bf16(vf, pf, o[c], 0, 0, 0);
         }
     }
 }
 DEVI void na_phase(const Params& p, LAS unsigned char* lds) {
     const int tid = threadIdx.x, wid = __builtin_amdgcn_readfirstlane(tid >> 6), lane = tid & 63, fr = lane & 15, fq = lane >> 4;
     const int hh = wid >> 2, qb = wid & 3;
-    const int jlo = qb <= 1 ? 0 : qb - 1, jhi = qb >= 2 ? 3 : qb + 1;
+    const int kc0 = qb == 0 ? 0 : (qb == 3 ? 32 : 16 * qb - 8);
     LAS float* rpbL = (LAS float*)(lds + NA_RPB_OFF);
     const int skey = tid >> 3, sch = (tid & 7) * 2;
     const int trq = (lane & 15) >> 2, trp = lane & 3;
@@ -671,16 +694,19 @@
         for (int c = 0; c < 4; ++c) o[c] = (f32x4){0.f, 0.f, 0.f, 0.f};
         for (int i = 0; i < 12; i += 2) {
             if (i + 2 < 12) NA_LOAD(i + 2, ka0, ka1, va0, va1);
-            na_tile(lds, lds + NA_TILE, i < 8, rpbL + hh * 465 + (r0 + i - r + 7) * 31 - w + 15, qf0, qf1, hh, fr, fq, trq, trp, w, cs, jlo, jhi, m_run, l_run, o);
+            if (i < 8) na_tile<true>(lds, lds + NA_TILE, rpbL + hh * 465 + (r0 + i - r + 7) * 31 - w + 15, qf0, qf1, hh, fr, fq, trq, trp, w, cs, kc0, m_run, l_run, o);
+            else na_tile<false>(lds, lds + NA_TILE, rpbL, qf0, qf1, hh, fr, fq, trq, trp, w, cs, kc0, m_run, l_run, o);
             NA_STORE(1, kb0, kb1, vb0, vb1);
             __syncthreads();
             if (i + 3 < 12) NA_LOAD(i + 3, kb0, kb1, vb0, vb1);
-            na_tile(lds + NA_BUF, lds + NA_BUF + NA_TILE, i + 1 < 8, rpbL + hh * 465 + (r0 + i + 1 - r + 7) * 31 - w + 15, qf0, qf1, hh, fr, fq, trq, trp, w, cs, jlo, jhi, m_run, l_run, o);
+            if (i < 8) na_tile<true>(lds + NA_BUF, lds + NA_BUF + NA_TILE, rpbL + hh * 465 + (r0 + i + 1 - r + 7) * 31 - w + 15, qf0, qf1, hh, fr, fq, trq, trp, w, cs, kc0, m_run, l_run, o);
+            else na_tile<false>(lds + NA_BUF, lds + NA_BUF + NA_TILE, rpbL, qf0, qf1, hh, fr, fq, trq, trp, w, cs, kc0, m_run, l_run, o);
             if (i + 2 < 12) NA_STORE(0, ka0, ka1, va0, va1);
             __syncthreads();
         }
 #undef NA_LOAD
 #undef NA_STORE
+        l_run = xsum16(l_run); l_run = xsum32(l_run);
         const float inv = 1.0f / l_run;
         bf16_t* op = p.A + (size_t)(b * 4096 + r * 64 + qb * 16 + fr) * 1024 + (hp * 2 + hh) * 64 + 4 * fq;
 #pragma unroll
@@ -792,45 +818,45 @@
         if (IN(0)) for (int rep_ = 0; rep_ < REP0; ++rep_) {
             mod_gemv(p, lf);
             s5_tables(p, lf);
-            transpose_w(p.w_up1, p.wup1t, D, 2 * DFF, true, lf);
-            transpose_w(p.w_dn1, p.wdn1t, DFF, D, false, lf);
-            transpose_w(p.w_in, p.wint, D, 2048, false, lf);
-            transpose_w(p.w_glu, p.wglut, 512, 512, false, lf);
-            transpose_w(p.w_out, p.woutt, D, D, false, lf);
-            transpose_w(p.w_up2, p.wup2t, D, 2 * DFF, true, lf);
-            transpose_w(p.w_dn2, p.wdn2t, DFF, D, false, lf);
+            transpose_all(p, lf);
         }
         SEAM(0);
         if (IN(1)) for (int rep_ = 0; rep_ < REP1; ++rep_) { modulate_in(p); toeplitz_expand(p); }
         SEAM(1);
         if (IN(2)) for (int rep_ = 0; rep_ < REP2; ++rep_) { pg8::Gemm g{p.A, p.wup1t, D, D, D}; pg8::StaticOrder S; S.init(MALL, 2 * DFF, G, cid); EpiSwiglu E{p.hid}; pg8::gemm_phase(lds, g, S, E); }
         SEAM(2);
-        if (IN(3)) for (int rep_ = 0; rep_ < REP3; ++rep_) { pg8::Gemm g{p.hid, p.wdn1t, DFF, DFF, DFF}; pg8::StaticOrder S; S.init(MALL, D, G, cid); EpiResGate E{p.x, p.ctx, p.V, p.mod, 2, 0.5f}; pg8::gemm_phase(lds, g, S, E); }
+        if (IN(3)) for (int rep_ = 0; rep_ < REP3; ++rep_) { pg8::Gemm g{p.hid, p.wdn1t, DFF, DFF, DFF}; pg8::StaticOrder S; S.init(MLAT, D, G, cid); EpiResGate E{p.x, p.ctx, p.V, p.mod, 2, 0.5f}; pg8::gemm_phase(lds, g, S, E); }
         SEAM(3);
-        if (IN(4)) for (int rep_ = 0; rep_ < REP4; ++rep_) ln_phase(p, MALL, 0, nullptr, p.stats, true, 3);
+        if (IN(4)) {
+            const int Gc = G >= 64 ? 32 : 0;
+            if (cid < Gc || Gc == 0) { pg8::Gemm g{p.hid, p.wdn1t, DFF, DFF, DFF}; pg8::GroupOrder S{1, 8, 4, 0, 0, Gc ? Gc : G, cid, MLAT / 256}; EpiResGate E{p.x, p.ctx, p.V, p.mod, 2, 0.5f}; pg8::gemm_phase(lds, g, S, E); }
+            if (cid >= Gc) for (int rep_ = 0; rep_ < REP4; ++rep_) ln_phase(p, 0, MLAT, cid - Gc, G - Gc, 0, nullptr, p.stats, true, 3);
+        }
         SEAM(4);
-        if (IN(5)) for (int rep_ = 0; rep_ < REP5; ++rep_) { pg8::Gemm g{p.A, p.wint, D, D, D}; pg8::StaticOrder S; S.init(MALL, 2048, G, cid); EpiQKVU E{p.qkv, p.Ur}; pg8::gemm_phase(lds, g, S, E); }
+        if (IN(5)) ln_phase(p, MLAT, MALL, cid, G, 0, nullptr, nullptr, true, 3);
         SEAM(5);
-        if (IN(6)) {
+        if (IN(6)) for (int rep_ = 0; rep_ < REP6; ++rep_) { pg8::Gemm g{p.A, p.wint, D, D, D}; pg8::StaticOrder S; S.init(MALL, 2048, G, cid); EpiQKVU E{p.qkv, p.Ur}; pg8::gemm_phase(lds, g, S, E); }
+        SEAM(6);
+        if (IN(7)) {
             { pg8::Gemm g{p.Ur, p.wE, UR_LD, 512, 512}; pg8::GroupOrder S{32, 5, 1, 5, 1, G, cid}; EpiF32 E{p.E, 256}; pg8::gemm_phase(lds, g, S, E); }
-            for (int rep_ = 0; rep_ < REP6; ++rep_) na_phase(p, lds);
-        }
-        SEAM(6);
-        if (IN(7)) for (int rep_ = 0; rep_ < REP7; ++rep_) s5_scan(p);
+            for (int rep_ = 0; rep_ < REP7; ++rep_) na_phase(p, lds);
+        }
         SEAM(7);
-        if (IN(8)) for (int rep_ = 0; rep_ < REP8; ++rep_) { pg8::Gemm g{p.Ur, p.wY, UR_LD, UR_LD, UR_LD}; pg8::GroupOrder S{32, 4, 2, 5, 2, G, cid}; EpiS5Y E{p.qkv}; pg8::gemm_phase(lds, g, S, E); }
+        if (IN(8)) for (int rep_ = 0; rep_ < REP8; ++rep_) s5_scan(p);
         SEAM(8);
-        if (IN(9)) for (int rep_ = 0; rep_ < REP9; ++rep_) { pg8::Gemm g{p.qkv, p.wglut, 512, 512, 512}; pg8::StaticOrder S; S.init(MLAT, 512, G, cid); EpiGlu E{p.qkv, p.b_glu, p.A}; pg8::gemm_phase(lds, g, S, E); }
+        if (IN(9)) for (int rep_ = 0; rep_ < REP9; ++rep_) { pg8::Gemm g{p.Ur, p.wY, UR_LD, UR_LD, UR_LD}; pg8::GroupOrder S{32, 4, 2, 5, 2, G, cid}; EpiS5Y E{p.qkv}; pg8::gemm_phase(lds, g, S, E); }
         SEAM(9);
-        if (IN(10)) { pg8::Gemm g{p.A, p.woutt, D, D, D}; pg8::StaticOrder S; S.init(MLAT, D, G, cid); EpiLnResGate E{p.V, p.stats, p.ln_g, p.ln_b, p.mod, 5, 1.0f}; pg8::gemm_phase(lds, g, S, E); }
+        if (IN(10)) for (int rep_ = 0; rep_ < REP10; ++rep_) { pg8::Gemm g{p.qkv, p.wglut, 512, 512, 512}; pg8::StaticOrder S; S.init(MLAT, 512, G, cid); EpiGlu E{p.qkv, p.b_glu, p.A}; pg8::gemm_phase(lds, g, S, E); }
         SEAM(10);
-        if (IN(11)) for (int rep_ = 0; rep_ < REP11; ++rep_) ln_phase(p, MLAT, 1, nullptr, p.stats, true, 6);
+        if (IN(11)) { pg8::Gemm g{p.A, p.woutt, D, D, D}; pg8::StaticOrder S; S.init(MLAT, D, G, cid); EpiLnResGate E{p.V, p.stats, p.ln_g, p.ln_b, p.mod, 5, 1.0f}; pg8::gemm_phase(lds, g, S, E); }
         SEAM(11);
-        if (IN(12)) for (int rep_ = 0; rep_ < REP12; ++rep_) { pg8::Gemm g{p.A, p.wup2t, D, D, D}; pg8::StaticOrder S; S.init(MLAT, 2 * DFF, G, cid); EpiSwiglu E{p.hid}; pg8::gemm_phase(lds, g, S, E); }
+        if (IN(12)) for (int rep_ = 0; rep_ < REP12; ++rep_) ln_phase(p, 0, MLAT, cid, G, 1, nullptr, p.stats, true, 6);
         SEAM(12);
-        if (IN(13)) { pg8::Gemm g{p.hid, p.wdn2t, DFF, DFF, DFF}; pg8::StaticOrder S; S.init(MLAT, D, G, cid); EpiLnResGate E{p.V, p.stats, p.ln_g + 1024, p.ln_b + 1024, p.mod, 8, 0.5f}; pg8::gemm_phase(lds, g, S, E); }
+        if (IN(13)) for (int rep_ = 0; rep_ < REP13; ++rep_) { pg8::Gemm g{p.A, p.wup2t, D, D, D}; pg8::StaticOrder S; S.init(MLAT, 2 * DFF, G, cid); EpiSwiglu E{p.hid}; pg8::gemm_phase(lds, g, S, E); }
         SEAM(13);
-        if (IN(14)) for (int rep_ = 0; rep_ < REP14; ++rep_) ln_phase(p, MLAT, 2, p.out, nullptr, false, 0);
+        if (IN(14)) { pg8::Gemm g{p.hid, p.wdn2t, DFF, DFF, DFF}; pg8::StaticOrder S; S.init(MLAT, D, G, cid); EpiLnResGate E{p.V, p.stats, p.ln_g + 1024, p.ln_b + 1024, p.mod, 8, 0.5f}; pg8::gemm_phase(lds, g, S, E); }
+        SEAM(14);
+        if (IN(15)) for (int rep_ = 0; rep_ < REP15; ++rep_) ln_phase(p, 0, MLAT, cid, G, 2, p.out, nullptr, false, 0);
 }
 
 extern "C" void kernel_launch(void* const* d_in, const int* in_sizes, int n_in, void* d_out, int out_size, void* d_ws, size_t ws_size, hipStream_t stream) {
```

Measured after the change: 1.869 ms. 6.9% less time.
